# Kernel optimization log

Hardware: AMD Instinct MI355X
Metric: run time of the kernel (lower is better)

Reference implementation:

```python
"""Hybrid decoder block: parallel GLA + S5 token mixers merged by per-channel sigmoid gates, then a squared-ReLU MLP, with sandwich RMSNorm and Hymba-style meta tokens.

Inputs: x (BATCH, SEQ, D_MODEL) plus parameters (stacked with a leading DEPTH axis per layer; meta tokens shared).
Output: (BATCH, SEQ, D_MODEL).
"""
import jax, jax.numpy as jnp
from jax import lax
import numpy as np

D_MODEL = 1024
BATCH = 8
SEQ = 4096
DEPTH = 1

N_META = 16
CHUNK = 64
N_PAD = CHUNK - N_META
GLA_HEADS = 4
GLA_DK = 128
GLA_DV = 256
GLA_KEY = GLA_HEADS * GLA_DK
GLA_VAL = GLA_HEADS * GLA_DV
GATE_RANK = 16
GATE_TAU = 16.0
SSM_WIDTH = D_MODEL
SSM_GROUP = 16
SSM_GROUPS = SSM_WIDTH // SSM_GROUP
SSM_STATE = 64
D_FF = 4 * D_MODEL
EPS = 1e-6

Q_END = GLA_KEY
K_END = Q_END + GLA_KEY
V_END = K_END + GLA_VAL
R_END = V_END + GLA_VAL
A_END = R_END + GATE_RANK
U_END = A_END + SSM_WIDTH
G1_END = U_END + D_MODEL
IN_WIDTH = G1_END + D_MODEL


def rmsnorm(x, g):
    xf = x.astype(jnp.float32)
    ms = jnp.mean(xf * xf, axis=-1, keepdims=True)
    return (xf * lax.rsqrt(ms + EPS) * g.astype(jnp.float32)).astype(x.dtype)


def gla_chunked(q, k, v, log_a):
    """Causal gated linear attention. q,k,log_a: (B,P,H,DK); v: (B,P,H,DV); P % CHUNK == 0.
    S_t = diag(alpha_t) S_{t-1} + k_t^T v_t ; o_t = q_t S_t."""
    bsz, p, h, dk = q.shape
    dv = v.shape[-1]
    nc = p // CHUNK

    def to_chunks(t):
        return t.reshape(bsz, nc, CHUNK, h, t.shape[-1]).transpose(1, 0, 3, 2, 4)

    qc, kc, vc = to_chunks(q), to_chunks(k), to_chunks(v)
    b = jnp.cumsum(to_chunks(log_a).astype(jnp.float32), axis=3)
    b_ref = b[:, :, :, CHUNK // 2:CHUNK // 2 + 1, :]
    q_in = qc * jnp.exp(b - b_ref)
    k_in = kc * jnp.exp(b_ref - b)
    mask = jnp.tril(jnp.ones((CHUNK, CHUNK), dtype=bool))
    scores = jnp.where(mask, jnp.einsum('nbhid,nbhjd->nbhij', q_in, k_in), 0.0)
    o_intra = jnp.einsum('nbhij,nbhjv->nbhiv', scores, vc.astype(jnp.float32))

    b_last = b[:, :, :, -1:, :]
    q_inter = qc * jnp.exp(b)
    k_state = kc * jnp.exp(b_last - b)
    decay_chunk = jnp.exp(b_last[:, :, :, 0, :])

    def step(state, inp):
        qi, ks, vv, dc = inp
        o = jnp.einsum('bhid,bhdv->bhiv', qi, state)
        new_state = dc[..., None] * state + jnp.einsum('bhjd,bhjv->bhdv', ks, vv.astype(jnp.float32))
        return new_state, o

    s0 = jnp.zeros((bsz, h, dk, dv), jnp.float32)
    _, o_inter = lax.scan(step, s0, (q_inter, k_state, vc, decay_chunk))
    o = (o_intra + o_inter).transpose(1, 0, 3, 2, 4).reshape(bsz, p, h, dv)
    return o.astype(v.dtype)


def _complex_combine(e1, e2):
    a1r, a1i, b1r, b1i = e1
    a2r, a2i, b2r, b2i = e2
    return (a2r * a1r - a2i * a1i,
            a2r * a1i + a2i * a1r,
            a2r * b1r - a2i * b1i + b2r,
            a2r * b1i + a2i * b1r + b2i)


def s5_ssm(u, a_re, a_im, log_step, b_re, b_im, c_re, c_im, d_skip):
    """Grouped complex-diagonal S5 layer, ZOH discretised. u: (B,P,SSM_WIDTH) -> (B,P,SSM_WIDTH).
    x_t = Lbar x_{t-1} + Bbar u_t ; y_t = Re(C x_t) + D u_t (per group of 16 channels)."""
    bsz, p, _ = u.shape
    g, n, hg = SSM_GROUPS, SSM_STATE, SSM_GROUP
    ar = a_re.astype(jnp.float32)
    ai = a_im.astype(jnp.float32)
    dt = jnp.exp(log_step.astype(jnp.float32))[:, None]
    mag = jnp.exp(ar * dt)
    lam_re, lam_im = mag * jnp.cos(ai * dt), mag * jnp.sin(ai * dt)
    zr, zi = lam_re - 1.0, lam_im
    den = ar * ar + ai * ai
    fr = (zr * ar + zi * ai) / den
    fi = (zi * ar - zr * ai) / den
    br, bi = b_re.astype(jnp.float32), b_im.astype(jnp.float32)
    bb_re = fr[..., None] * br - fi[..., None] * bi
    bb_im = fr[..., None] * bi + fi[..., None] * br
    cr, ci = c_re.astype(jnp.float32), c_im.astype(jnp.float32)

    nc = p // CHUNK
    uc = u.reshape(bsz, nc, CHUNK, g, hg).transpose(1, 0, 2, 3, 4)
    lam_b_re = jnp.broadcast_to(lam_re, (bsz, CHUNK, g, n))
    lam_b_im = jnp.broadcast_to(lam_im, (bsz, CHUNK, g, n))

    def step(carry, u_blk):
        h_re, h_im = carry
        uf = u_blk.astype(jnp.float32)
        bu_re = jnp.einsum('bcgh,gnh->bcgn', uf, bb_re)
        bu_im = jnp.einsum('bcgh,gnh->bcgn', uf, bb_im)
        acc_re, acc_im, x_re, x_im = lax.associative_scan(
            _complex_combine, (lam_b_re, lam_b_im, bu_re, bu_im), axis=1)
        s_re = x_re + acc_re * h_re[:, None] - acc_im * h_im[:, None]
        s_im = x_im + acc_re * h_im[:, None] + acc_im * h_re[:, None]
        y = jnp.einsum('bcgn,ghn->bcgh', s_re, cr) - jnp.einsum('bcgn,ghn->bcgh', s_im, ci)
        return (s_re[:, -1], s_im[:, -1]), y

    carry0 = (jnp.zeros((bsz, g, n), jnp.float32), jnp.zeros((bsz, g, n), jnp.float32))
    _, y = lax.scan(step, carry0, uc)
    y = y.transpose(1, 0, 2, 3, 4).reshape(bsz, p, g * hg)
    return (y + d_skip.astype(jnp.float32) * u.astype(jnp.float32)).astype(u.dtype)


def setup_inputs(seed: int = 0) -> dict:
    key = jax.random.key(seed)
    ks = jax.random.split(key, 24)
    nrm = lambda k, shape, s: jax.random.normal(k, shape, jnp.float32) * s
    gain = lambda k, shape: 1.0 + 0.05 * jax.random.normal(k, shape, jnp.float32)
    L = DEPTH
    x = jax.random.normal(ks[0], (BATCH, SEQ, D_MODEL), jnp.float32)
    meta_tokens = nrm(ks[1], (N_META, D_MODEL), 1.0)
    g_mix_pre = gain(ks[2], (L, D_MODEL))
    w_in = nrm(ks[3], (L, D_MODEL, IN_WIDTH), D_MODEL ** -0.5)
    w_gate_up = nrm(ks[4], (L, GATE_RANK, GLA_KEY), GATE_RANK ** -0.5)
    b_gate = 1.0 + 0.5 * jax.random.normal(ks[5], (L, GLA_KEY), jnp.float32)
    gla_norm_g = gain(ks[6], (L, GLA_HEADS, GLA_DV))
    w_o_gla = nrm(ks[7], (L, GLA_VAL, D_MODEL), GLA_VAL ** -0.5)
    n_idx = jnp.arange(SSM_STATE, dtype=jnp.float32)
    a_re = -0.5 + 0.01 * jax.random.normal(ks[8], (L, SSM_GROUPS, SSM_STATE), jnp.float32)
    a_im = jnp.broadcast_to(jnp.pi * n_idx, (L, SSM_GROUPS, SSM_STATE)) + 0.0
    log_step = jax.random.uniform(ks[9], (L, SSM_GROUPS), jnp.float32,
                                  minval=float(np.log(1e-3)), maxval=float(np.log(1e-1)))
    b_re = nrm(ks[10], (L, SSM_GROUPS, SSM_STATE, SSM_GROUP), (2 * SSM_GROUP) ** -0.5)
    b_im = nrm(ks[11], (L, SSM_GROUPS, SSM_STATE, SSM_GROUP), (2 * SSM_GROUP) ** -0.5)
    c_re = nrm(ks[12], (L, SSM_GROUPS, SSM_GROUP, SSM_STATE), (2 * SSM_STATE) ** -0.5)
    c_im = nrm(ks[13], (L, SSM_GROUPS, SSM_GROUP, SSM_STATE), (2 * SSM_STATE) ** -0.5)
    d_skip = nrm(ks[14], (L, SSM_WIDTH), 1.0)
    w_glu = nrm(ks[15], (L, SSM_WIDTH, 2 * D_MODEL), SSM_WIDTH ** -0.5)
    b_glu = nrm(ks[16], (L, 2 * D_MODEL), 0.02)
    w_out = nrm(ks[17], (L, D_MODEL, D_MODEL), D_MODEL ** -0.5)
    g_mix_post = gain(ks[18], (L, D_MODEL))
    g_ffn_pre = gain(ks[19], (L, D_MODEL))
    w_ff1 = nrm(ks[20], (L, D_MODEL, D_FF), D_MODEL ** -0.5)
    w_ff2 = nrm(ks[21], (L, D_FF, D_MODEL), D_FF ** -0.5)
    g_ffn_post = gain(ks[22], (L, D_MODEL))
    return {"x": x, "meta_tokens": meta_tokens, "g_mix_pre": g_mix_pre, "w_in": w_in,
            "w_gate_up": w_gate_up, "b_gate": b_gate, "gla_norm_g": gla_norm_g, "w_o_gla": w_o_gla,
            "a_re": a_re, "a_im": a_im, "log_step": log_step, "b_re": b_re, "b_im": b_im,
            "c_re": c_re, "c_im": c_im, "d_skip": d_skip, "w_glu": w_glu, "b_glu": b_glu,
            "w_out": w_out, "g_mix_post": g_mix_post, "g_ffn_pre": g_ffn_pre, "w_ff1": w_ff1,
            "w_ff2": w_ff2, "g_ffn_post": g_ffn_post}


def reference(x, meta_tokens, g_mix_pre, w_in, w_gate_up, b_gate, gla_norm_g, w_o_gla,
              a_re, a_im, log_step, b_re, b_im, c_re, c_im, d_skip, w_glu, b_glu,
              w_out, g_mix_post, g_ffn_pre, w_ff1, w_ff2, g_ffn_post):
    bsz, seq, dm = x.shape
    meta = jnp.broadcast_to(meta_tokens.astype(x.dtype)[None], (bsz, N_META, dm))
    h = jnp.concatenate([meta, x], axis=1)
    p = N_PAD + N_META + seq

    def pad(t):
        return jnp.pad(t, ((0, 0), (N_PAD, 0), (0, 0)))

    def heads(t, d):
        return t.reshape(bsz, p, GLA_HEADS, d)

    for l in range(DEPTH):
        xn = rmsnorm(h, g_mix_pre[l])
        proj = xn @ w_in[l]
        q = proj[..., :Q_END]
        k = proj[..., Q_END:K_END]
        v = proj[..., K_END:V_END]
        r = proj[..., V_END:R_END]
        a_low = proj[..., R_END:A_END]
        u = proj[..., A_END:U_END]
        z_gla = proj[..., U_END:G1_END]
        z_ssm = proj[..., G1_END:]

        log_a = jax.nn.log_sigmoid((a_low @ w_gate_up[l] + b_gate[l]).astype(jnp.float32)) / GATE_TAU
        o = gla_chunked(heads(pad(q), GLA_DK) * (GLA_DK ** -0.5), heads(pad(k), GLA_DK),
                        heads(pad(v), GLA_DV), heads(pad(log_a), GLA_DK))[:, N_PAD:]
        o = rmsnorm(o, gla_norm_g[l]).reshape(bsz, N_META + seq, GLA_VAL) * jax.nn.silu(r)
        y_gla = o @ w_o_gla[l]

        y_s = s5_ssm(pad(u), a_re[l], a_im[l], log_step[l], b_re[l], b_im[l],
                     c_re[l], c_im[l], d_skip[l])[:, N_PAD:]
        g_s = jax.nn.gelu(y_s)
        glu = g_s @ w_glu[l] + b_glu[l]
        y_ssm = glu[..., :D_MODEL] * jax.nn.sigmoid(glu[..., D_MODEL:])

        mixed = jax.nn.sigmoid(z_gla) * y_gla + jax.nn.sigmoid(z_ssm) * y_ssm
        h = h + rmsnorm(mixed @ w_out[l], g_mix_post[l])

        hn = rmsnorm(h, g_ffn_pre[l])
        f = jnp.square(jax.nn.relu(hn @ w_ff1[l])) @ w_ff2[l]
        h = h + rmsnorm(f, g_ffn_post[l])

    return h[:, N_META:]
```

## Files before the change

kernel.hip:

```cpp
#include <hip/hip_runtime.h>
#include <cstdio>
#include <cstdint>

#ifndef PROBE_REP_MASK
#define PROBE_REP_MASK 0
#endif
#ifndef MK_N_LAUNCHES
#define MK_N_LAUNCHES 1
#endif

namespace pg8 {
#define PG8_LAS __attribute__((address_space(3)))
typedef unsigned short bf16_t;
typedef short bf16x8 __attribute__((ext_vector_type(8)));
typedef float f32x4 __attribute__((ext_vector_type(4)));
typedef float f32x2 __attribute__((ext_vector_type(2)));
typedef unsigned u32x4 __attribute__((ext_vector_type(4)));
constexpr int BM = 256, BK = 64, HALF = 128, HTB = HALF * BK * 2, STAGE_BYTES = 8 * HTB, NXCD = 8, WGM = 8;

__host__ __device__ __forceinline__ int lds_byte(int r, int c) { const int st = (r >> 4) * 2 + (c >> 5), rr = r & 15, cc = c & 31, ob = rr * 64 + cc * 2; return st * 1024 + (ob ^ (((ob >> 9) & 1) << 5)); }
__host__ __device__ __forceinline__ void stage_rc(int b, int& R, int& C) { const int st = b / 1024, sb = b % 1024, swz = sb ^ (((sb >> 9) & 1) << 5); R = (st >> 1) * 16 + swz / 64; C = (st & 1) * 32 + (swz % 64) / 2; }
__host__ __device__ __forceinline__ int perm32(int rho) { const int n = rho >> 4, i = rho & 15; return 8 * (i >> 2) + 4 * n + (i & 3); }

struct Unit { int pm, pn; };
struct Gemm { const bf16_t* A; const bf16_t* Bt; int lda, ldb, K, tstepB_rows; };

struct StaticOrder {
    int nM, nN, nwg, G, c;
    __host__ __device__ void init(int M, int N, int G_, int c_) { nM = M / BM; nN = N / BM; nwg = nM * nN; G = G_; c = c_; }
    __host__ __device__ bool next(int i, Unit& u) const {
        const long L = (long)i * G + c; if (L >= nwg) return false;
        int wgid = (int)L; { const int q = nwg / NXCD, r = nwg % NXCD, xcd = wgid % NXCD, off = wgid / NXCD; wgid = (xcd < r ? xcd * (q + 1) : r * (q + 1) + (xcd - r) * q) + off; }
        const int nig = WGM * nN, gid = wgid / nig, fm = gid * WGM, gsz = (nM - fm) < WGM ? (nM - fm) : WGM;
        u.pm = fm + ((wgid % nig) % gsz); u.pn = (wgid % nig) / gsz; return true;
    }
};
struct GroupOrder {
    int G, c;
    __host__ __device__ bool next(int i, Unit& u) const { const int L = i * G + c; if (L >= 512) return false; u.pm = L; u.pn = L >> 3; return true; }
};

__device__ __forceinline__ unsigned cvt_pk_bf16(float lo, float hi) { unsigned r; asm volatile("v_cvt_pk_bf16_f32 %0, %1, %2" : "=v"(r) : "v"(lo), "v"(hi)); return r; }
__device__ __forceinline__ float bflo(unsigned w) { return __uint_as_float(w << 16); }
__device__ __forceinline__ float bfhi(unsigned w) { return __uint_as_float(w & 0xffff0000u); }
__device__ __forceinline__ float sigmoidf_(float x) { return __builtin_amdgcn_rcpf(1.0f + __expf(-x)); }
__device__ __forceinline__ float logsigf_(float x) { return fminf(x, 0.f) - log1pf(__expf(-fabsf(x))); }
__device__ __forceinline__ float gelu_tanh(float x) { const float z = 0.7978845608028654f * (x + 0.044715f * x * x * x); return x * __builtin_amdgcn_rcpf(1.0f + __expf(-2.0f * z)); }
__device__ __forceinline__ u32x4 pack8(const f32x4& a, const f32x4& b) { u32x4 w; w.x = cvt_pk_bf16(a[0], a[1]); w.y = cvt_pk_bf16(a[2], a[3]); w.z = cvt_pk_bf16(b[0], b[1]); w.w = cvt_pk_bf16(b[2], b[3]); return w; }

struct EpiF32 {
    static constexpr bool PERM = false;
    float* C; int ldc;
    __device__ __forceinline__ void operator()(const f32x4 (&acc)[2][2][4][2], const Unit& u, int wr, int wc, int fr, int fq) const {
        const int row0 = u.pm * BM + wr * 64 + fr, col0 = u.pn * BM + wc * 32 + 4 * fq;
#pragma unroll
        for (int ai = 0; ai < 2; ++ai)
#pragma unroll
            for (int m = 0; m < 4; ++m) { float* rowp = C + (size_t)(row0 + ai * HALF + m * 16) * ldc + col0;
#pragma unroll
                for (int bj = 0; bj < 2; ++bj)
#pragma unroll
                    for (int n = 0; n < 2; ++n) *(f32x4*)(rowp + bj * HALF + n * 16) = acc[ai][bj][m][n]; }
    }
};
struct EpiIn {
    static constexpr bool PERM = true;
    bf16_t *Q, *K, *V, *SR, *UH, *SZG, *SZS, *LA; const float* b_gate;
    template <int KIND>
    __device__ __forceinline__ void run(const f32x4 (&acc)[2][2][4][2], bf16_t* base, int ld, int row0, int col0) const {
#pragma unroll
        for (int bj = 0; bj < 2; ++bj) {
            const int c = col0 + bj * HALF;
            f32x4 b0 = (f32x4){0.f, 0.f, 0.f, 0.f}, b1 = b0;
            if (KIND == 5) { b0 = *(const f32x4*)(b_gate + c); b1 = *(const f32x4*)(b_gate + c + 4); }
#pragma unroll
            for (int ai = 0; ai < 2; ++ai)
#pragma unroll
                for (int m = 0; m < 4; ++m) {
                    const int row = row0 + ai * HALF + m * 16;
                    f32x4 v0 = acc[ai][bj][m][0], v1 = acc[ai][bj][m][1];
                    if (KIND == 0) { v0 = v0 * 0.08838834764831845f; v1 = v1 * 0.08838834764831845f; }
                    if (KIND == 2) {
#pragma unroll
                        for (int j = 0; j < 4; ++j) { v0[j] = v0[j] * sigmoidf_(v0[j]); v1[j] = v1[j] * sigmoidf_(v1[j]); } }
                    if (KIND == 4) {
#pragma unroll
                        for (int j = 0; j < 4; ++j) { v0[j] = sigmoidf_(v0[j]); v1[j] = sigmoidf_(v1[j]); } }
                    if (KIND == 5) {
#pragma unroll
                        for (int j = 0; j < 4; ++j) { v0[j] = logsigf_(v0[j] + b0[j]) * 0.0625f; v1[j] = logsigf_(v1[j] + b1[j]) * 0.0625f; } }
                    bf16_t* p = (KIND == 3) ? base + ((size_t)((c >> 4) * 2048 + (row >> 4)) * 384 + (row & 15) * 16 + (c & 15))
                                            : base + ((size_t)row * ld + c);
                    *(u32x4*)p = pack8(v0, v1);
                }
        }
    }
    __device__ __forceinline__ void operator()(const f32x4 (&acc)[2][2][4][2], const Unit& u, int wr, int wc, int fr, int fq) const {
        const int pn = u.pn; const int row0 = u.pm * BM + wr * 64 + fr, cw = wc * 32 + 8 * fq;
        if (pn < 2)       run<0>(acc, Q, 512, row0, pn * 256 + cw);
        else if (pn < 4)  run<1>(acc, K, 512, row0, (pn - 2) * 256 + cw);
        else if (pn < 8)  run<1>(acc, V, 1024, row0, (pn - 4) * 256 + cw);
        else if (pn < 12) run<2>(acc, SR, 1024, row0, (pn - 8) * 256 + cw);
        else if (pn < 16) run<3>(acc, UH, 0, row0, (pn - 12) * 256 + cw);
        else if (pn < 20) run<4>(acc, SZG, 1024, row0, (pn - 16) * 256 + cw);
        else if (pn < 24) run<4>(acc, SZS, 1024, row0, (pn - 20) * 256 + cw);
        else              run<5>(acc, LA, 512, row0, (pn - 24) * 256 + cw);
    }
};
struct EpiE {
    static constexpr bool PERM = true;
    bf16_t* UH;
    __device__ __forceinline__ void operator()(const f32x4 (&acc)[2][2][4][2], const Unit& u, int wr, int wc, int fr, int fq) const {
        const int row0 = u.pm * BM + wr * 64 + fr, col0 = 256 + wc * 32 + 8 * fq;
#pragma unroll
        for (int ai = 0; ai < 2; ++ai)
#pragma unroll
            for (int m = 0; m < 4; ++m) *(u32x4*)(UH + (size_t)(row0 + ai * HALF + m * 16) * 384 + col0) = pack8(acc[ai][0][m][0], acc[ai][0][m][1]);
    }
};
struct EpiS {
    static constexpr bool PERM = true;
    bf16_t* GS;
    __device__ __forceinline__ void operator()(const f32x4 (&acc)[2][2][4][2], const Unit& u, int wr, int wc, int fr, int fq) const {
        const int g = u.pn; const int rg0 = (u.pm & 7) * BM + wr * 64 + fr;
        bf16_t* base = GS + ((size_t)(rg0 * 16 + wc * 2 + (fq >> 1)) * 1024 + g * 16 + (fq & 1) * 8);
#pragma unroll
        for (int ai = 0; ai < 2; ++ai)
#pragma unroll
            for (int m = 0; m < 4; ++m) {
#pragma unroll
                for (int bj = 0; bj < 2; ++bj) {
                    f32x4 v0 = acc[ai][bj][m][0], v1 = acc[ai][bj][m][1];
#pragma unroll
                    for (int j = 0; j < 4; ++j) { v0[j] = gelu_tanh(v0[j]); v1[j] = gelu_tanh(v1[j]); }
                    *(u32x4*)(base + (size_t)(ai * HALF + m * 16) * 16384 + bj * 8192) = pack8(v0, v1); }
                asm volatile("" ::: "memory"); }
    }
};
struct EpiYG {
    static constexpr bool PERM = true;
    const bf16_t* SZG; bf16_t* YG;
    __device__ __forceinline__ void operator()(const f32x4 (&acc)[2][2][4][2], const Unit& u, int wr, int wc, int fr, int fq) const {
        const int row0 = u.pm * BM + wr * 64 + fr, col0 = u.pn * BM + wc * 32 + 8 * fq;
#pragma unroll
        for (int ai = 0; ai < 2; ++ai)
#pragma unroll
            for (int m = 0; m < 4; ++m)
#pragma unroll
                for (int bj = 0; bj < 2; ++bj) { const size_t off = (size_t)(row0 + ai * HALF + m * 16) * 1024 + col0 + bj * HALF;
                    const u32x4 z = *(const u32x4*)(SZG + off); f32x4 v0 = acc[ai][bj][m][0], v1 = acc[ai][bj][m][1];
                    v0[0] *= bflo(z.x); v0[1] *= bfhi(z.x); v0[2] *= bflo(z.y); v0[3] *= bfhi(z.y); v1[0] *= bflo(z.z); v1[1] *= bfhi(z.z); v1[2] *= bflo(z.w); v1[3] *= bfhi(z.w);
                    *(u32x4*)(YG + off) = pack8(v0, v1); }
    }
};
struct EpiGlu {
    static constexpr bool PERM = true;
    const bf16_t *YG, *SZS; bf16_t* MIX; const float* b_glu;
    __device__ __forceinline__ void operator()(const f32x4 (&acc)[2][2][4][2], const Unit& u, int wr, int wc, int fr, int fq) const {
        const int row0 = u.pm * BM + wr * 64 + fr, c = u.pn * HALF + wc * 32 + 8 * fq;
        const f32x4 bv0 = *(const f32x4*)(b_glu + c), bv1 = *(const f32x4*)(b_glu + c + 4), bg0 = *(const f32x4*)(b_glu + 1024 + c), bg1 = *(const f32x4*)(b_glu + 1024 + c + 4);
#pragma unroll
        for (int ai = 0; ai < 2; ++ai)
#pragma unroll
            for (int m = 0; m < 4; ++m) { const size_t off = (size_t)(row0 + ai * HALF + m * 16) * 1024 + c;
                const u32x4 y = *(const u32x4*)(YG + off), z = *(const u32x4*)(SZS + off);
                f32x4 v0 = acc[ai][0][m][0] + bv0, v1 = acc[ai][0][m][1] + bv1, g0 = acc[ai][1][m][0] + bg0, g1 = acc[ai][1][m][1] + bg1;
#pragma unroll
                for (int j = 0; j < 4; ++j) { v0[j] *= sigmoidf_(g0[j]); v1[j] *= sigmoidf_(g1[j]); }
                v0[0] = bflo(y.x) + bflo(z.x) * v0[0]; v0[1] = bfhi(y.x) + bfhi(z.x) * v0[1]; v0[2] = bflo(y.y) + bflo(z.y) * v0[2]; v0[3] = bfhi(y.y) + bfhi(z.y) * v0[3];
                v1[0] = bflo(y.z) + bflo(z.z) * v1[0]; v1[1] = bfhi(y.z) + bfhi(z.z) * v1[1]; v1[2] = bflo(y.w) + bflo(z.w) * v1[2]; v1[3] = bfhi(y.w) + bfhi(z.w) * v1[3];
                *(u32x4*)(MIX + off) = pack8(v0, v1); }
    }
};
struct EpiRelu2 {
    static constexpr bool PERM = true;
    bf16_t* O; int ldc;
    __device__ __forceinline__ void operator()(const f32x4 (&acc)[2][2][4][2], const Unit& u, int wr, int wc, int fr, int fq) const {
        const int row0 = u.pm * BM + wr * 64 + fr, col0 = u.pn * BM + wc * 32 + 8 * fq;
#pragma unroll
        for (int ai = 0; ai < 2; ++ai)
#pragma unroll
            for (int m = 0; m < 4; ++m)
#pragma unroll
                for (int bj = 0; bj < 2; ++bj) { f32x4 v0 = acc[ai][bj][m][0], v1 = acc[ai][bj][m][1];
#pragma unroll
                    for (int j = 0; j < 4; ++j) { const float a = fmaxf(v0[j], 0.f), b = fmaxf(v1[j], 0.f); v0[j] = a * a; v1[j] = b * b; }
                    *(u32x4*)(O + (size_t)(row0 + ai * HALF + m * 16) * ldc + col0 + bj * HALF) = pack8(v0, v1); }
    }
};

template <class Epi, class Sched, bool ALIGN_EPI>
__device__ __forceinline__ void gemm_phase(PG8_LAS unsigned char* lds, const Gemm g, const Sched& S, const Epi& E, const int wid  ) {
    int lane_ = (int)__builtin_amdgcn_mbcnt_hi(~0u, __builtin_amdgcn_mbcnt_lo(~0u, 0u)); asm volatile("" : "+v"(lane_));
    const int lane = lane_, tid = wid * 64 + lane, wr = wid >> 2, wc = wid & 3, fr = lane & 15, fq = lane >> 4;
    const int nt = g.K / BK;
    unsigned voffA[2], voffB[2];
#pragma unroll
    for (int i = 0; i < 2; ++i) { int R, C; stage_rc(tid * 16 + i * 8192, R, C); const int Rb = Epi::PERM ? ((R & ~31) + perm32(R & 31)) : R;
        voffA[i] = (unsigned)(R * g.lda + C) * 2u; voffB[i] = (unsigned)(Rb * g.ldb + C) * 2u; }
    const size_t kstep = (size_t)(BK * 2);
    const size_t hstepA = (size_t)HALF * g.lda * 2, hstepB = (size_t)HALF * g.ldb * 2;
    const size_t tstepA = 2 * hstepA, tstepB = (size_t)g.tstepB_rows * g.ldb * 2;
    const unsigned ldsw = (unsigned)wid * 1024u;
    const int aoff = lds_byte(wr * 64 + fr, fq * 8), boff = lds_byte(wc * 32 + fr, fq * 8);
#define PG8_SA(b, h) (((b) * 2 + (h)) * HTB)
#define PG8_SB(b, h) ((4 + (b) * 2 + (h)) * HTB)
#define PG8_STAGE(bufoff, gbase, voff) do { _Pragma("unroll") for (int _i = 0; _i < 2; ++_i) \
        __builtin_amdgcn_global_load_lds((const unsigned*)((const char*)(gbase) + (voff)[_i]), (PG8_LAS unsigned*)(lds + (bufoff) + ldsw + _i * 8192), 16, 0, 0); } while (0)
#define PG8_LDA(dst, b, h) do { _Pragma("unroll") for (int m = 0; m < 4; ++m) _Pragma("unroll") for (int k = 0; k < 2; ++k) dst[m][k] = *(const PG8_LAS bf16x8*)(lds + PG8_SA(b, h) + aoff + m * 2048 + k * 1024); } while (0)
#define PG8_LDB(dst, b, h) do { _Pragma("unroll") for (int n = 0; n < 2; ++n) _Pragma("unroll") for (int k = 0; k < 2; ++k) dst[n][k] = *(const PG8_LAS bf16x8*)(lds + PG8_SB(b, h) + boff + n * 2048 + k * 1024); } while (0)
#define PG8_MMA(ai, bj, At, Bt) do { __builtin_amdgcn_s_setprio(1); _Pragma("unroll") for (int m = 0; m < 4; ++m) _Pragma("unroll") for (int n = 0; n < 2; ++n) _Pragma("unroll") for (int k = 0; k < 2; ++k) \
        acc[ai][bj][m][n] = __builtin_amdgcn_mfma_f32_16x16x32_bf16(Bt[n][k], At[m][k], acc[ai][bj][m][n], 0, 0, 0); __builtin_amdgcn_s_setprio(0); } while (0)
#define PG8_WAIT_V(n) asm volatile("s_waitcnt vmcnt(" #n ")" ::: "memory")
#define PG8_WAIT_L(n) asm volatile("s_waitcnt lgkmcnt(" #n ")" ::: "memory")
#define PG8_BAR __builtin_amdgcn_s_barrier()
#define PG8_SCHED __builtin_amdgcn_sched_barrier(0)
    Unit cur, nxt; int ui = 0;
    if (!S.next(0, cur)) return;
    f32x4 acc[2][2][4][2];
#pragma unroll
    for (int a = 0; a < 2; ++a)
#pragma unroll
        for (int b = 0; b < 2; ++b)
#pragma unroll
            for (int m = 0; m < 4; ++m)
#pragma unroll
                for (int n = 0; n < 2; ++n) acc[a][b][m][n] = (f32x4){0.f, 0.f, 0.f, 0.f};
    bf16x8 At[4][2], B0[2][2], B1[2][2];
    const char* cA = (const char*)g.A + (size_t)cur.pm * tstepA; const char* cB = (const char*)g.Bt + (size_t)cur.pn * tstepB;
    PG8_STAGE(PG8_SB(0, 0), cB, voffB); PG8_STAGE(PG8_SB(0, 1), cB + hstepB, voffB); PG8_STAGE(PG8_SA(0, 0), cA, voffA); PG8_STAGE(PG8_SA(0, 1), cA + hstepA, voffA);
    if (wr == 1) PG8_BAR;
    PG8_WAIT_V(2); PG8_BAR;
    PG8_STAGE(PG8_SB(1, 0), cB + kstep, voffB); PG8_STAGE(PG8_SA(1, 0), cA + kstep, voffA); PG8_STAGE(PG8_SB(1, 1), cB + hstepB + kstep, voffB);
    PG8_WAIT_V(6); PG8_BAR;
    for (;;) {
        const bool has_next = S.next(ui + 1, nxt);
        const char* nA = has_next ? (const char*)g.A + (size_t)nxt.pm * tstepA : cA; const char* nB = has_next ? (const char*)g.Bt + (size_t)nxt.pn * tstepB : cB;
        for (int t = 0; t < nt; t += 2) {
            const bool last = (t == nt - 2);
            const char* a1 = cA + (size_t)(t + 1) * kstep;
            const char* a2 = last ? nA : cA + (size_t)(t + 2) * kstep; const char* b2 = last ? nB : cB + (size_t)(t + 2) * kstep;
            const char* a3 = a2 + kstep; const char* b3 = b2 + kstep;
            PG8_LDB(B0, 0, 0); PG8_LDB(B1, 0, 1); PG8_SCHED; PG8_LDA(At, 0, 0); PG8_STAGE(PG8_SA(1, 1), a1 + hstepA, voffA);
            PG8_WAIT_V(8); PG8_WAIT_L(0); PG8_BAR; PG8_MMA(0, 0, At, B0); PG8_MMA(0, 1, At, B1); PG8_BAR; PG8_SCHED;
            PG8_LDA(At, 0, 1); PG8_STAGE(PG8_SB(0, 0), b2, voffB); PG8_STAGE(PG8_SB(0, 1), b2 + hstepB, voffB); PG8_STAGE(PG8_SA(0, 0), a2, voffA);
            PG8_WAIT_V(8); PG8_WAIT_L(0); PG8_BAR; PG8_MMA(1, 0, At, B0); PG8_MMA(1, 1, At, B1); PG8_BAR; PG8_SCHED;
            PG8_LDB(B0, 1, 0); PG8_LDB(B1, 1, 1); PG8_SCHED; PG8_LDA(At, 1, 0); PG8_STAGE(PG8_SA(0, 1), a2 + hstepA, voffA);
            PG8_WAIT_V(8); PG8_WAIT_L(0); PG8_BAR; PG8_MMA(0, 0, At, B0); PG8_MMA(0, 1, At, B1); PG8_BAR; PG8_SCHED;
            PG8_LDA(At, 1, 1); PG8_STAGE(PG8_SB(1, 0), b3, voffB); PG8_STAGE(PG8_SB(1, 1), b3 + hstepB, voffB); PG8_STAGE(PG8_SA(1, 0), a3, voffA);
            PG8_WAIT_V(8); PG8_WAIT_L(0); PG8_BAR; PG8_MMA(1, 0, At, B0); PG8_MMA(1, 1, At, B1); PG8_BAR; PG8_SCHED;
        }
        if constexpr (ALIGN_EPI) { if (wr == 0) PG8_BAR; }
        { int le = (int)__builtin_amdgcn_mbcnt_hi(~0u, __builtin_amdgcn_mbcnt_lo(~0u, 0u)); asm volatile("" : "+v"(le)); E(acc, cur, wr, wc, le & 15, le >> 4); }
        if (!has_next) break;
#pragma unroll
        for (int a = 0; a < 2; ++a)
#pragma unroll
            for (int b = 0; b < 2; ++b)
#pragma unroll
                for (int m = 0; m < 4; ++m)
#pragma unroll
                    for (int n = 0; n < 2; ++n) acc[a][b][m][n] = (f32x4){0.f, 0.f, 0.f, 0.f};
        cur = nxt; cA = nA; cB = nB; ++ui;
        if constexpr (ALIGN_EPI) { if (wr == 1) PG8_BAR; }
    }
    PG8_WAIT_V(0);
    if constexpr (!ALIGN_EPI) { if (wr == 0) PG8_BAR; }
    PG8_BAR;
#undef PG8_SA
#undef PG8_SB
#undef PG8_STAGE
#undef PG8_LDA
#undef PG8_LDB
#undef PG8_MMA
#undef PG8_WAIT_V
#undef PG8_WAIT_L
#undef PG8_BAR
#undef PG8_SCHED
}
}

constexpr int NWAVES = 8;
constexpr int BATCH = 8, SEQ = 4096, D = 1024, M = BATCH * SEQ, NMETA = 16;
constexpr int NH = 4, DKH = 128, DVH = 256, GKEY = 512, GVAL = 1024, RANK = 16;
constexpr int SG = 64, SHG = 16, SN = 64, FF = 4096, IN_W = 6160, NIN = 6656;
constexpr int SRC_A = 3072, SRC_U = 3088;
constexpr float EPS = 1e-6f;
constexpr int N_LAUNCHES = MK_N_LAUNCHES;
constexpr int N_PHASES = 11;

constexpr size_t MiB = 1u << 20;
constexpr size_t WS_CTL = 0, CTL_ZERO_BYTES = 1 * MiB;
constexpr size_t WS_SMALL = 1 * MiB;
constexpr size_t WS_WIN = 2 * MiB, WS_WO = 15 * MiB, WS_WGLU = 17 * MiB, WS_WOUT = 21 * MiB, WS_WFF1 = 23 * MiB, WS_WFF2 = 31 * MiB;
constexpr size_t WS_TZ = 39 * MiB;
constexpr size_t WS_MS = 51 * MiB;
constexpr size_t WS_XN = 56 * MiB;
constexpr size_t WS_Q = 120 * MiB, WS_K = 152 * MiB, WS_V = 184 * MiB, WS_SR = 248 * MiB, WS_LA = 312 * MiB, WS_UH = 344 * MiB;
constexpr size_t WS_GS = 120 * MiB;
constexpr size_t WS_YG = 184 * MiB;
constexpr size_t WS_MIX = 248 * MiB;
constexpr size_t WS_T = 312 * MiB;
constexpr size_t WS_F1 = 120 * MiB;
constexpr size_t WS_T2 = 376 * MiB;
constexpr size_t WS_DS = 440 * MiB;
constexpr size_t WS_END = 504 * MiB;
constexpr size_t SM_KM = 0;
constexpr size_t SM_VM = SM_KM + 16 * 512 * 4;
constexpr size_t SM_AL = SM_VM + 16 * 1024 * 4;
constexpr size_t SM_UM = SM_AL + 16 * 16 * 4;
constexpr size_t SM_L16 = SM_UM + 16 * 1024 * 4;
constexpr size_t SM_END = SM_L16 + 64 * 64 * 2 * 4;
static_assert(SM_END <= MiB, "small region");
constexpr int CW_BAR = 4096;

constexpr int RING_BYTES = 139264;
constexpr int LDSCTL_OFF = RING_BYTES, MISC_OFF = LDSCTL_OFF + 320;
constexpr int LDS_BYTES = 147456;

#define GAS __attribute__((address_space(1)))
#define LAS __attribute__((address_space(3)))
typedef unsigned short bf16;
typedef unsigned v4u __attribute__((ext_vector_type(4)));
typedef unsigned v2u __attribute__((ext_vector_type(2)));
typedef float f32x4 __attribute__((ext_vector_type(4)));
typedef float f32x16 __attribute__((ext_vector_type(16)));
typedef short bf16x8 __attribute__((ext_vector_type(8)));
#define LDS_WAIT() asm volatile("s_waitcnt lgkmcnt(0)" ::: "memory")
#define VM_WAIT() asm volatile("s_waitcnt vmcnt(0)" ::: "memory")
__device__ __forceinline__ unsigned f2bf(float f) { unsigned u = __builtin_bit_cast(unsigned, f); return (u + 0x7fffu + ((u >> 16) & 1u)) >> 16; }
__device__ __forceinline__ unsigned pk2(float lo, float hi) { return f2bf(lo) | (f2bf(hi) << 16); }
__device__ __forceinline__ float bf2f(bf16 b) { return __uint_as_float((unsigned)b << 16); }

#define XB_TMO      128
#define XB_XCNT(j)  (256  + 64 * (j))
#define XB_XSUB(j)  (1280 + 64 * (j))
#define XB_XGEN(j)  (2304 + 64 * (j))
#define XB_TOP      3328
#define XB_TOPGEN   3392
#define XCD_BAR_WORDS 3456
#define XB_SPIN_CAP (1u << 18)
__device__ __forceinline__ unsigned xb_ld(unsigned* p)              { return __hip_atomic_load(p, __ATOMIC_RELAXED, __HIP_MEMORY_SCOPE_AGENT); }
__device__ __forceinline__ unsigned xb_add(unsigned* p, unsigned v) { return __hip_atomic_fetch_add(p, v, __ATOMIC_RELAXED, __HIP_MEMORY_SCOPE_AGENT); }
__device__ __forceinline__ unsigned xb_xcc_id() { return (unsigned)__builtin_amdgcn_s_getreg((3 << 11) | 20) & 0xFu; }
#define XB_SPIN(cond, bar) do { unsigned _sp = 0; while (cond) { __builtin_amdgcn_s_sleep(1); \
    if ((++_sp & 255u) == 0u) { if (xb_ld(&(bar)[XB_TMO])) break; if (_sp > XB_SPIN_CAP) { atomicAdd(&(bar)[XB_TMO], 1u); break; } } } } while (0)
struct XcdBarrier { unsigned* bar; unsigned x; volatile LAS unsigned* st; };
__device__ __forceinline__ XcdBarrier xcd_barrier_post(unsigned* bar, volatile LAS unsigned* st, bool t0) {
    XcdBarrier b; b.bar = bar; b.x = xb_xcc_id(); b.st = st;
    if (t0) (void)xb_add(&bar[XB_XCNT(b.x)], 1u);
    return b;
}
__device__ __forceinline__ void xcd_barrier_complete(unsigned* bar, unsigned x, unsigned& nloc, unsigned& nx) {
    const unsigned G = gridDim.x * gridDim.y * gridDim.z;
    unsigned sum, cnt, mine, sp = 0u;
    for (;;) {
        sum = 0u; cnt = 0u; mine = 0u;
#pragma unroll
        for (unsigned j = 0; j < 16; ++j) { const unsigned c = xb_ld(&bar[XB_XCNT(j)]); sum += c; cnt += (c > 0u) ? 1u : 0u; mine = (j == x) ? c : mine; }
        if (sum == G) break;
        __builtin_amdgcn_s_sleep(1);
        if ((++sp & 255u) == 0u) { if (xb_ld(&bar[XB_TMO])) break; if (sp > XB_SPIN_CAP) { atomicAdd(&bar[XB_TMO], 1u); break; } }
    }
    nloc = mine > 0u ? mine : 1u; nx = cnt > 0u ? cnt : 1u;
}
__device__ __forceinline__ void xcd_barrier(const XcdBarrier& b, bool t0) {
    asm volatile("s_waitcnt vmcnt(0)" ::: "memory");
    __syncthreads();
    if (t0) {
        unsigned* bar = b.bar;
        __builtin_amdgcn_s_waitcnt(0);
        unsigned nloc = b.st[0], nx = b.st[1];
        if (nloc == 0u) { xcd_barrier_complete(bar, b.x, nloc, nx); b.st[0] = nloc; b.st[1] = nx; }
        const unsigned old = xb_add(&bar[XB_XSUB(b.x)], 1u);
        const unsigned gen = old / nloc;
        if (old + 1u == (gen + 1u) * nloc) {
            __builtin_amdgcn_fence(__ATOMIC_RELEASE, "agent");
            asm volatile("s_waitcnt vmcnt(0)" ::: "memory");
            const unsigned og = xb_add(&bar[XB_TOP], 1u);
            const unsigned tg = og / nx;
            if (og + 1u == (tg + 1u) * nx) xb_add(&bar[XB_TOPGEN], 1u);
            else XB_SPIN(xb_ld(&bar[XB_TOPGEN]) == tg, bar);
            __builtin_amdgcn_fence(__ATOMIC_ACQUIRE, "agent");
            xb_add(&bar[XB_XGEN(b.x)], 1u);
            asm volatile("s_waitcnt vmcnt(0)" ::: "memory");
        } else {
            XB_SPIN(xb_ld(&bar[XB_XGEN(b.x)]) == gen, bar);
            __builtin_amdgcn_fence(__ATOMIC_ACQUIRE, "agent");
            asm volatile("s_waitcnt vmcnt(0)" ::: "memory");
        }
    }
    __syncthreads();
}

struct Args { const float* in[24]; float* out; unsigned char* ws; int ph_lo, ph_hi, li, pad; };

__device__ __forceinline__ int launder_idx(int i) { asm volatile("" : "+s"(i)); return i; }
__device__ __forceinline__ float wave_sum(float v) {
#pragma unroll
    for (int o = 1; o < 64; o <<= 1) v += __shfl_xor(v, o);
    return v;
}

__device__ __forceinline__ void p0_transpose_item(const float* W, int ldw, int src_col0, int K, bf16* WT, int dst_row0, LAS float* scr, int kb, int lane) {
    const int k0 = 64 * kb;
#pragma unroll 8
    for (int i = 0; i < 32; ++i) { const int kk = 2 * i + (lane >> 5); scr[kk * 33 + (lane & 31)] = W[(size_t)(k0 + kk) * ldw + src_col0 + (lane & 31)]; }
    LDS_WAIT(); asm volatile("" ::: "memory");
    const int c = lane & 7;
#pragma unroll
    for (int j = 0; j < 4; ++j) { const int n = (lane >> 3) + 8 * j; const LAS float* s = scr + (8 * c) * 33 + n;
        v4u o; o.x = pk2(s[0 * 33], s[1 * 33]); o.y = pk2(s[2 * 33], s[3 * 33]); o.z = pk2(s[4 * 33], s[5 * 33]); o.w = pk2(s[6 * 33], s[7 * 33]);
        *(GAS v4u*)(WT + (size_t)(dst_row0 + n) * K + k0 + 8 * c) = o; }
    LDS_WAIT(); asm volatile("" ::: "memory");
}
__device__ __forceinline__ void rms_row_to_bf16(const float* xrow, const float* gain, bf16* orow, int lane) {
    const GAS f32x4* xr = (const GAS f32x4*)xrow + lane; const GAS f32x4* gr = (const GAS f32x4*)gain + lane;
    f32x4 v[4]; float s = 0.f;
#pragma unroll
    for (int j = 0; j < 4; ++j) { v[j] = xr[64 * j]; s += (v[j].x * v[j].x + v[j].y * v[j].y) + (v[j].z * v[j].z + v[j].w * v[j].w); }
    const float rs = 1.0f / sqrtf(wave_sum(s) * (1.f / 1024.f) + EPS);
    GAS unsigned long long* o8 = (GAS unsigned long long*)orow + lane;
#pragma unroll
    for (int j = 0; j < 4; ++j) { const f32x4 g = gr[64 * j];
        o8[64 * j] = (unsigned long long)pk2(v[j].x * rs * g.x, v[j].y * rs * g.y) | ((unsigned long long)pk2(v[j].z * rs * g.z, v[j].w * rs * g.w) << 32); }
}
struct cpx { float r, i; };
__device__ __forceinline__ cpx cmul(cpx a, cpx b) { return cpx{a.r * b.r - a.i * b.i, a.r * b.i + a.i * b.r}; }

namespace gla {
typedef short s16x4 __attribute__((ext_vector_type(4)));
typedef short v4i16_t __attribute__((ext_vector_type(4)));
constexpr int QP = 136, XP = 160, VP = 288, PP = 72, OP = 264;
constexpr int O_QE = 0, O_B = 17408, O_KI = O_B + 33792, O_KX = O_KI + 17408, O_V = O_KX + 64 * XP * 2, O_P = O_V + 64 * VP * 2, O_DK = O_P + 64 * PP * 2, O_TOT = O_DK + 512, O_END = O_TOT + 2048;
static_assert(O_END <= RING_BYTES, "gla lds");
__device__ __forceinline__ s16x4 tr4(const LAS unsigned char* p) { return __builtin_bit_cast(s16x4, __builtin_amdgcn_ds_read_tr16_b64_v4i16((LAS v4i16_t*)p)); }
__device__ __forceinline__ bf16x8 cat8(s16x4 a, s16x4 b) { return __builtin_shufflevector(a, b, 0, 1, 2, 3, 4, 5, 6, 7); }

struct Pref { unsigned la[8]; v4u k[2], q[2], v[4]; };
template <bool WANT_O>
__device__ __forceinline__ void prefetch(Pref& pf, const bf16* __restrict__ Qg, const bf16* __restrict__ Kg, const bf16* __restrict__ LAg, const bf16* __restrict__ Vg, int m0, int h, int tid) {
    const int kc = tid & 127, tq = tid >> 7;
    const bf16* lp = LAg + (size_t)(m0 + 16 * tq) * GKEY + h * DKH + kc;
#pragma unroll
    for (int i = 0; i < 8; ++i) pf.la[i] = (unsigned)lp[(size_t)(2 * i) * GKEY] | ((unsigned)lp[(size_t)(2 * i + 1) * GKEY] << 16);
#pragma unroll
    for (int i = 0; i < 2; ++i) { const size_t o = (size_t)(m0 + (tid >> 4) + 32 * i) * GKEY + h * DKH + (tid & 15) * 8;
        pf.k[i] = *(const GAS v4u*)(Kg + o); if (WANT_O) pf.q[i] = *(const GAS v4u*)(Qg + o); }
#pragma unroll
    for (int j = 0; j < 4; ++j) pf.v[j] = *(const GAS v4u*)(Vg + (size_t)(m0 + (tid >> 5) + 16 * j) * GVAL + h * DVH + (tid & 31) * 8);
}

template <bool WANT_O>
__device__ __forceinline__ void chunk(LAS unsigned char* lds, const bf16* __restrict__ Qg, const bf16* __restrict__ Kg, const bf16* __restrict__ LAg, const bf16* __restrict__ Vg,
                                      const bf16* __restrict__ SRg, const float* __restrict__ gn, bf16* __restrict__ OG, int m0, int m0n, int h, f32x16 (&S)[4], Pref& pf, float& dsum,
                                      int tid, int wid, int lane) {
    LAS bf16* QE = (LAS bf16*)(lds + O_QE); LAS float* Bm = (LAS float*)(lds + O_B); LAS bf16* OT = (LAS bf16*)(lds + O_B); LAS bf16* KI = (LAS bf16*)(lds + O_KI);
    LAS bf16* KX = (LAS bf16*)(lds + O_KX); LAS bf16* Vs = (LAS bf16*)(lds + O_V); LAS bf16* P = (LAS bf16*)(lds + O_P);
    LAS float* DKs = (LAS float*)(lds + O_DK); LAS float* TOT = (LAS float*)(lds + O_TOT);
    const int kc = tid & 127, tq = tid >> 7;
    float c16[16];
    { float run = 0.f;
#pragma unroll
      for (int i = 0; i < 8; ++i) { run += pg8::bflo(pf.la[i]); c16[2 * i] = run; run += pg8::bfhi(pf.la[i]); c16[2 * i + 1] = run; }
      TOT[tq * 128 + kc] = run; }
    LDS_WAIT(); __builtin_amdgcn_s_barrier(); asm volatile("" ::: "memory");
    { const float t0 = TOT[kc], t1 = TOT[128 + kc], t2 = TOT[256 + kc], t3 = TOT[384 + kc];
      const float off = tq == 0 ? 0.f : (tq == 1 ? t0 : (tq == 2 ? t0 + t1 : t0 + t1 + t2));
      if (tq == 0) dsum += (t0 + t1) + (t2 + t3);
#pragma unroll
      for (int i = 0; i < 16; ++i) Bm[(16 * tq + i) * 128 + kc] = off + c16[i]; }
#pragma unroll
    for (int j = 0; j < 4; ++j) *(LAS v4u*)(Vs + ((tid >> 5) + 16 * j) * VP + (tid & 31) * 8) = pf.v[j];
    LDS_WAIT(); __builtin_amdgcn_s_barrier(); asm volatile("" ::: "memory");
    { const int kblk = (tid & 15) * 8, b16 = kblk & ~15, p0 = b16 + ((kblk & 8) ? 4 : 0), p1 = b16 + ((kblk & 8) ? 12 : 8);
#pragma unroll
      for (int i = 0; i < 2; ++i) { const int t = (tid >> 4) + 32 * i;
        const f32x4 b0 = *(const LAS f32x4*)(Bm + t * 128 + kblk), b1 = *(const LAS f32x4*)(Bm + t * 128 + kblk + 4);
        float e[8], r[8];
#pragma unroll
        for (int j = 0; j < 4; ++j) { e[j] = __expf(b0[j]); e[4 + j] = __expf(b1[j]); }
#pragma unroll
        for (int j = 0; j < 8; ++j) r[j] = __builtin_amdgcn_rcpf(e[j]);
        const v4u kw = pf.k[i];
        const float k0 = pg8::bflo(kw.x) * r[0], k1 = pg8::bfhi(kw.x) * r[1], k2 = pg8::bflo(kw.y) * r[2], k3 = pg8::bfhi(kw.y) * r[3];
        const float k4 = pg8::bflo(kw.z) * r[4], k5 = pg8::bfhi(kw.z) * r[5], k6 = pg8::bflo(kw.w) * r[6], k7 = pg8::bfhi(kw.w) * r[7];
        const unsigned w0 = pk2(k0, k1), w1 = pk2(k2, k3), w2 = pk2(k4, k5), w3 = pk2(k6, k7);
        *(LAS v4u*)(KX + t * XP + kblk) = (v4u){w0, w1, w2, w3};
        if (WANT_O) {
            *(LAS v2u*)(KI + t * QP + p0) = (v2u){w0, w1}; *(LAS v2u*)(KI + t * QP + p1) = (v2u){w2, w3};
            const v4u qw = pf.q[i];
            const unsigned q0 = pk2(pg8::bflo(qw.x) * e[0], pg8::bfhi(qw.x) * e[1]), q1 = pk2(pg8::bflo(qw.y) * e[2], pg8::bfhi(qw.y) * e[3]);
            const unsigned q2 = pk2(pg8::bflo(qw.z) * e[4], pg8::bfhi(qw.z) * e[5]), q3 = pk2(pg8::bflo(qw.w) * e[6], pg8::bfhi(qw.w) * e[7]);
            *(LAS v2u*)(QE + t * QP + p0) = (v2u){q0, q1}; *(LAS v2u*)(QE + t * QP + p1) = (v2u){q2, q3};
        } }
      if (tid < 16) { const f32x4 l0 = *(const LAS f32x4*)(Bm + 63 * 128 + 8 * tid), l1 = *(const LAS f32x4*)(Bm + 63 * 128 + 8 * tid + 4);
        *(LAS f32x4*)(DKs + 8 * tid) = (f32x4){__expf(l0[0]), __expf(l0[1]), __expf(l0[2]), __expf(l0[3])};
        *(LAS f32x4*)(DKs + 8 * tid + 4) = (f32x4){__expf(l1[0]), __expf(l1[1]), __expf(l1[2]), __expf(l1[3])}; } }
    if (m0n >= 0) prefetch<WANT_O>(pf, Qg, Kg, LAg, Vg, m0n, h, tid);
    LDS_WAIT(); __builtin_amdgcn_s_barrier(); asm volatile("" ::: "memory");
    const int fr = lane & 15, fq = lane >> 4, r = lane & 31, hh = lane >> 5, v0 = 32 * wid;
    const int trq = (lane & 15) >> 2, trp = lane & 3, blk = (lane >> 4) & 1;
    if (WANT_O) {
#pragma unroll
        for (int rep = 0; rep < 2; ++rep) {
            const int idx = wid + 8 * rep;
            if (idx < 10) {
                const int ti = idx >= 6 ? 3 : (idx >= 3 ? 2 : (idx >= 1 ? 1 : 0)), si = idx - (ti * (ti + 1)) / 2;
                pg8::f32x4 acc = (pg8::f32x4){0.f, 0.f, 0.f, 0.f};
#pragma unroll
                for (int ks = 0; ks < 4; ++ks) {
                    const bf16x8 a = *(const LAS bf16x8*)(QE + (16 * ti + fr) * QP + 32 * ks + 8 * fq);
                    const bf16x8 b = *(const LAS bf16x8*)(KI + (16 * si + fr) * QP + 32 * ks + 8 * fq);
                    acc = __builtin_amdgcn_mfma_f32_16x16x32_bf16(a, b, acc, 0, 0, 0);
                }
                const int s = 16 * si + fr;
#pragma unroll
                for (int rg = 0; rg < 4; ++rg) { const int t = 16 * ti + 4 * fq + rg; P[t * PP + s] = (bf16)f2bf(s <= t ? acc[rg] : 0.f); }
            }
        }
        LDS_WAIT(); __builtin_amdgcn_s_barrier(); asm volatile("" ::: "memory");
    }
    bf16x8 vf[4];
    { const LAS unsigned char* vb = (const LAS unsigned char*)Vs + (8 * hh + trq) * (VP * 2) + (v0 + 16 * blk + 4 * trp) * 2;
#pragma unroll
      for (int ks = 0; ks < 4; ++ks) vf[ks] = cat8(tr4(vb + (16 * ks) * (VP * 2)), tr4(vb + (16 * ks + 4) * (VP * 2))); }
    f32x16 o[2];
    if (WANT_O) {
#pragma unroll
        for (int tt = 0; tt < 2; ++tt) {
#pragma unroll
            for (int j = 0; j < 16; ++j) o[tt][j] = 0.f;
#pragma unroll
            for (int ks = 0; ks < 4; ++ks) if (tt == 1 || ks < 2) {
                const bf16x8 a = *(const LAS bf16x8*)(P + (32 * tt + r) * PP + 16 * ks + 8 * hh);
                o[tt] = __builtin_amdgcn_mfma_f32_32x32x16_bf16(a, vf[ks], o[tt], 0, 0, 0);
            }
        }
#pragma unroll
        for (int kt = 0; kt < 4; ++kt)
#pragma unroll
            for (int s2 = 0; s2 < 2; ++s2) {
                v4u bw; bw.x = pk2(S[kt][8 * s2 + 0], S[kt][8 * s2 + 1]); bw.y = pk2(S[kt][8 * s2 + 2], S[kt][8 * s2 + 3]);
                bw.z = pk2(S[kt][8 * s2 + 4], S[kt][8 * s2 + 5]); bw.w = pk2(S[kt][8 * s2 + 6], S[kt][8 * s2 + 7]);
                const bf16x8 bfr = __builtin_bit_cast(bf16x8, bw);
#pragma unroll
                for (int tt = 0; tt < 2; ++tt) {
                    const bf16x8 a = *(const LAS bf16x8*)(QE + (32 * tt + r) * QP + 32 * kt + 16 * s2 + 8 * hh);
                    o[tt] = __builtin_amdgcn_mfma_f32_32x32x16_bf16(a, bfr, o[tt], 0, 0, 0);
                }
            }
    }
    { const LAS unsigned char* kb = (const LAS unsigned char*)KX + (8 * hh + trq) * (XP * 2) + (16 * blk + 4 * trp) * 2;
#pragma unroll
      for (int kt = 0; kt < 4; ++kt) {
#pragma unroll
        for (int ks = 0; ks < 4; ++ks) {
            const bf16x8 a = cat8(tr4(kb + (16 * ks) * (XP * 2) + 64 * kt), tr4(kb + (16 * ks + 4) * (XP * 2) + 64 * kt));
            S[kt] = __builtin_amdgcn_mfma_f32_32x32x16_bf16(a, vf[ks], S[kt], 0, 0, 0);
        }
#pragma unroll
        for (int g4 = 0; g4 < 4; ++g4) { const f32x4 d4 = *(const LAS f32x4*)(DKs + 32 * kt + 8 * g4 + 4 * hh);
#pragma unroll
            for (int e = 0; e < 4; ++e) S[kt][4 * g4 + e] *= d4[e]; }
      } }
    if (WANT_O) {
#pragma unroll
        for (int tt = 0; tt < 2; ++tt)
#pragma unroll
            for (int j = 0; j < 16; ++j) OT[(32 * tt + (j & 3) + 8 * (j >> 2) + 4 * hh) * OP + v0 + r] = (bf16)f2bf(o[tt][j]);
        LDS_WAIT(); __builtin_amdgcn_s_barrier(); asm volatile("" ::: "memory");
        const int t = tid >> 3, part = tid & 7;
        v4u ow[4], sw[4]; float q = 0.f;
        const size_t gbase = (size_t)(m0 + t) * GVAL + h * DVH + part * 8;
#pragma unroll
        for (int j = 0; j < 4; ++j) { sw[j] = *(const GAS v4u*)(SRg + gbase + 64 * j); ow[j] = *(const LAS v4u*)(OT + t * OP + part * 8 + 64 * j); }
#pragma unroll
        for (int j = 0; j < 4; ++j) { const float a0 = pg8::bflo(ow[j].x), a1 = pg8::bfhi(ow[j].x), a2 = pg8::bflo(ow[j].y), a3 = pg8::bfhi(ow[j].y), a4 = pg8::bflo(ow[j].z), a5 = pg8::bfhi(ow[j].z), a6 = pg8::bflo(ow[j].w), a7 = pg8::bfhi(ow[j].w);
            q += (a0 * a0 + a1 * a1) + (a2 * a2 + a3 * a3) + (a4 * a4 + a5 * a5) + (a6 * a6 + a7 * a7); }
        q += __shfl_xor(q, 1); q += __shfl_xor(q, 2); q += __shfl_xor(q, 4);
        const float rs = 1.0f / sqrtf(q * (1.f / 256.f) + EPS);
#pragma unroll
        for (int j = 0; j < 4; ++j) { const f32x4 g0 = *(const GAS f32x4*)(gn + h * DVH + part * 8 + 64 * j), g1 = *(const GAS f32x4*)(gn + h * DVH + part * 8 + 64 * j + 4);
            v4u w;
            w.x = pk2(pg8::bflo(ow[j].x) * rs * g0[0] * pg8::bflo(sw[j].x), pg8::bfhi(ow[j].x) * rs * g0[1] * pg8::bfhi(sw[j].x));
            w.y = pk2(pg8::bflo(ow[j].y) * rs * g0[2] * pg8::bflo(sw[j].y), pg8::bfhi(ow[j].y) * rs * g0[3] * pg8::bfhi(sw[j].y));
            w.z = pk2(pg8::bflo(ow[j].z) * rs * g1[0] * pg8::bflo(sw[j].z), pg8::bfhi(ow[j].z) * rs * g1[1] * pg8::bfhi(sw[j].z));
            w.w = pk2(pg8::bflo(ow[j].w) * rs * g1[2] * pg8::bflo(sw[j].w), pg8::bfhi(ow[j].w) * rs * g1[3] * pg8::bfhi(sw[j].w));
            *(GAS v4u*)(OG + gbase + 64 * j) = w; }
    }
}

__device__ __forceinline__ void meta_state(LAS unsigned char* lds, const float* KM, const float* VM, const float* AL, const float* wgu, const float* bgate, int h, f32x16 (&S)[4], int tid, int wid, int lane) {
    LAS float* LM = (LAS float*)lds;
    LAS float* KS = (LAS float*)(lds + 8192);
    const int kc = tid & 127, part = tid >> 7;
#pragma unroll
    for (int i = 0; i < 4; ++i) { const int s = 4 * part + i; float z = bgate[h * DKH + kc];
#pragma unroll
        for (int rr = 0; rr < RANK; ++rr) z += AL[s * RANK + rr] * wgu[rr * GKEY + h * DKH + kc];
        LM[s * 128 + kc] = pg8::logsigf_(z) * 0.0625f; }
    LDS_WAIT(); __syncthreads();
    if (part == 0) { float suf = 0.f;
        for (int s = 15; s >= 0; --s) { KS[s * 128 + kc] = KM[s * GKEY + h * DKH + kc] * __expf(suf); suf += LM[s * 128 + kc]; } }
    LDS_WAIT(); __syncthreads();
    const int r = lane & 31, hh = lane >> 5, v0 = 32 * wid;
    float vm[16];
#pragma unroll
    for (int s = 0; s < 16; ++s) vm[s] = VM[s * GVAL + h * DVH + v0 + r];
#pragma unroll
    for (int kt = 0; kt < 4; ++kt)
#pragma unroll
        for (int j = 0; j < 16; ++j) { const int k = 32 * kt + (j & 3) + 8 * (j >> 2) + 4 * hh; float a = 0.f;
#pragma unroll
            for (int s = 0; s < 16; ++s) a += KS[s * 128 + k] * vm[s];
            S[kt][j] = a; }
    LDS_WAIT(); __syncthreads();
}
}

__global__ void __launch_bounds__(NWAVES * 64, 2) fwd_kernel(Args args) {
    extern __shared__ __attribute__((aligned(16))) unsigned char lds_raw[];
    LAS unsigned char* lds = (LAS unsigned char*)lds_raw;
    volatile LAS unsigned* MISC = (volatile LAS unsigned*)(lds + MISC_OFF);
    const int G = gridDim.x; const int bx = blockIdx.x; const int vcu = (G % 8 == 0) ? (bx % 8) * (G / 8) + bx / 8 : bx;
    const int wave = __builtin_amdgcn_readfirstlane((int)threadIdx.x >> 6);
#define LANE_ID() ((int)__builtin_amdgcn_mbcnt_hi(~0u, __builtin_amdgcn_mbcnt_lo(~0u, 0u)))
#define T0() (wave == 0 && LANE_ID() == 0)
#define PHASE_IDS() int lane_ = LANE_ID(); asm volatile("" : "+v"(lane_)); const int lane = lane_, tid = wave * 64 + lane; const int gw = vcu * NWAVES + wave, NGW = G * NWAVES; (void)tid; (void)gw; (void)NGW
    unsigned char* ws = args.ws;
    unsigned* ctl = (unsigned*)(ws + WS_CTL);
#define INP(i) (args.in[launder_idx(i)])
#define x_in INP(0)
#define meta_tokens INP(1)
#define g_mix_pre INP(2)
#define w_in INP(3)
#define w_gate_up INP(4)
#define b_gate INP(5)
#define gla_norm_g INP(6)
#define w_o_gla INP(7)
#define a_re INP(8)
#define a_im INP(9)
#define log_step INP(10)
#define b_re INP(11)
#define b_im INP(12)
#define c_re INP(13)
#define c_im INP(14)
#define d_skip INP(15)
#define w_glu INP(16)
#define b_glu INP(17)
#define w_out INP(18)
#define g_mix_post INP(19)
#define g_ffn_pre INP(20)
#define w_ff1 INP(21)
#define w_ff2 INP(22)
#define g_ffn_post INP(23)
    float* out = args.out;
    bf16* WT_in = (bf16*)(ws + WS_WIN); bf16* WT_o = (bf16*)(ws + WS_WO); bf16* WT_glu = (bf16*)(ws + WS_WGLU); bf16* WT_out = (bf16*)(ws + WS_WOUT);
    bf16* WT_ff1 = (bf16*)(ws + WS_WFF1); bf16* WT_ff2 = (bf16*)(ws + WS_WFF2); bf16* TZ = (bf16*)(ws + WS_TZ); bf16* MS = (bf16*)(ws + WS_MS);
    bf16* XN = (bf16*)(ws + WS_XN); bf16* OG = XN; bf16* HN = XN;
    bf16* Qb = (bf16*)(ws + WS_Q); bf16* Kb = (bf16*)(ws + WS_K); bf16* Vb = (bf16*)(ws + WS_V); bf16* SR = (bf16*)(ws + WS_SR); bf16* LAb = (bf16*)(ws + WS_LA); bf16* UH = (bf16*)(ws + WS_UH);
    bf16* GS = (bf16*)(ws + WS_GS); bf16* YG = (bf16*)(ws + WS_YG); bf16* MIX = (bf16*)(ws + WS_MIX); float* T1 = (float*)(ws + WS_T);
    bf16* F1 = (bf16*)(ws + WS_F1); float* T2 = (float*)(ws + WS_T2);
    bf16* SZG = (bf16*)out; bf16* SZS = (bf16*)out + (size_t)M * D;
    float* KM = (float*)(ws + WS_SMALL + SM_KM); float* VM = (float*)(ws + WS_SMALL + SM_VM); float* AL = (float*)(ws + WS_SMALL + SM_AL);
    float* UM = (float*)(ws + WS_SMALL + SM_UM); float* L16 = (float*)(ws + WS_SMALL + SM_L16);
    float* DS = (float*)(ws + WS_DS); float* DD = (float*)(ws + WS_DS + 32 * MiB);

    for (int u = wave * 64 + LANE_ID(); u < (LDS_BYTES - LDSCTL_OFF) / 4; u += NWAVES * 64) ((LAS unsigned*)(lds + LDSCTL_OFF))[u] = 0u;
    __syncthreads();
    XcdBarrier bar; bar.bar = ctl + CW_BAR; bar.x = 0; bar.st = nullptr;
    if (N_LAUNCHES == 1) bar = xcd_barrier_post(ctl + CW_BAR, MISC + 8, T0());
    const int lo = args.ph_lo, hi = args.ph_hi;
#define IN(k) (lo <= (k) && (k) < hi)
#define SEAM(k) do { if (IN(k) && IN((k) + 1)) xcd_barrier(bar, T0()); } while (0)

    if (IN(0)) for (int rep_ = 0; rep_ <= ((PROBE_REP_MASK >> 0) & 1); ++rep_) {
        PHASE_IDS();
        if (vcu < 41) {
            LAS float* XNM = (LAS float*)lds;
            LAS float* PART = (LAS float*)(lds + 65536);
#pragma unroll
            for (int rr = 0; rr < 2; ++rr) { const int row = 2 * wave + rr;
                const GAS f32x4* xr = (const GAS f32x4*)(meta_tokens + (size_t)row * D) + lane; const GAS f32x4* gr = (const GAS f32x4*)g_mix_pre + lane;
                f32x4 v[4]; float s = 0.f;
#pragma unroll
                for (int j = 0; j < 4; ++j) { v[j] = xr[64 * j]; s += (v[j].x * v[j].x + v[j].y * v[j].y) + (v[j].z * v[j].z + v[j].w * v[j].w); }
                const float rs = 1.0f / sqrtf(wave_sum(s) * (1.f / 1024.f) + EPS);
#pragma unroll
                for (int j = 0; j < 4; ++j) { const f32x4 g = gr[64 * j]; *(LAS f32x4*)(XNM + row * 1024 + 4 * lane + 256 * j) = (f32x4){v[j].x * rs * g.x, v[j].y * rs * g.y, v[j].z * rs * g.z, v[j].w * rs * g.w}; } }
            LDS_WAIT(); __syncthreads();
            const int it = vcu; int src, ncol; float* dst; int dld, dcol;
            if (it < 8)       { src = 512 + 64 * it;          ncol = 64; dst = KM; dld = 512;  dcol = 64 * it; }
            else if (it < 24) { src = 1024 + 64 * (it - 8);   ncol = 64; dst = VM; dld = 1024; dcol = 64 * (it - 8); }
            else if (it == 24){ src = SRC_A;                  ncol = 16; dst = AL; dld = 16;   dcol = 0; }
            else              { src = SRC_U + 64 * (it - 25); ncol = 64; dst = UM; dld = 1024; dcol = 64 * (it - 25); }
            float acc[16];
#pragma unroll
            for (int rr = 0; rr < 16; ++rr) acc[rr] = 0.f;
            const bool colok = lane < ncol;
            for (int k4 = 0; k4 < 32; ++k4) { const int k = 128 * wave + 4 * k4;
                float wv[4];
#pragma unroll
                for (int e = 0; e < 4; ++e) wv[e] = colok ? w_in[(size_t)(k + e) * IN_W + src + lane] : 0.f;
#pragma unroll
                for (int rr = 0; rr < 16; ++rr) { const f32x4 xv = *(const LAS f32x4*)(XNM + rr * 1024 + k); acc[rr] += (xv.x * wv[0] + xv.y * wv[1]) + (xv.z * wv[2] + xv.w * wv[3]); } }
#pragma unroll
            for (int rr = 0; rr < 16; ++rr) PART[(wave * 16 + rr) * 64 + lane] = acc[rr];
            LDS_WAIT(); __syncthreads();
#pragma unroll
            for (int e = 0; e < 2; ++e) { const int idx = tid + 512 * e, rr = idx >> 6, col = idx & 63; float s = 0.f;
#pragma unroll
                for (int w = 0; w < 8; ++w) s += PART[(w * 16 + rr) * 64 + col];
                if (col < ncol) dst[rr * dld + dcol + col] = s; }
            LDS_WAIT(); __syncthreads();
        }
        LAS float* scr = (LAS float*)(lds + wave * 16384);
        constexpr int I_IN = 192 * 16, I_O = 32 * 16, I_GLU = 64 * 16, I_OUT = 32 * 16, I_FF1 = 128 * 16, I_FF2 = 32 * 64;
        constexpr int I_WA = 8 * 128, I_SSM = 64 * 16, I_XN = M;
        constexpr int NITEMS = I_IN + I_O + I_GLU + I_OUT + I_FF1 + I_FF2 + I_WA + I_SSM + I_XN;
        for (int it = gw; it < NITEMS; it += NGW) {
            int r = it;
            if (r < I_IN) { const int rb = r >> 4, kb = r & 15, d0 = 32 * rb; p0_transpose_item(w_in, IN_W, d0 < 3072 ? d0 : d0 + 16, D, WT_in, d0, scr, kb, lane); continue; } r -= I_IN;
            if (r < I_O) { const int rb = r >> 4, kb = r & 15; p0_transpose_item(w_o_gla, D, 32 * rb, GVAL, WT_o, 32 * rb, scr, kb, lane); continue; } r -= I_O;
            if (r < I_GLU) { const int rb = r >> 4, kb = r & 15, d0 = 32 * rb, pn = d0 >> 8, wi = d0 & 255;
                p0_transpose_item(w_glu, 2 * D, wi < 128 ? 128 * pn + wi : 1024 + 128 * pn + (wi - 128), D, WT_glu, d0, scr, kb, lane); continue; } r -= I_GLU;
            if (r < I_OUT) { const int rb = r >> 4, kb = r & 15; p0_transpose_item(w_out, D, 32 * rb, D, WT_out, 32 * rb, scr, kb, lane); continue; } r -= I_OUT;
            if (r < I_FF1) { const int rb = r >> 4, kb = r & 15; p0_transpose_item(w_ff1, FF, 32 * rb, D, WT_ff1, 32 * rb, scr, kb, lane); continue; } r -= I_FF1;
            if (r < I_FF2) { const int rb = r >> 6, kb = r & 63; p0_transpose_item(w_ff2, D, 32 * rb, FF, WT_ff2, 32 * rb, scr, kb, lane); continue; } r -= I_FF2;
            if (r < I_WA) {
                const int nb = r >> 7, kb = r & 127, n = 64 * nb + lane;
                float wg[16];
#pragma unroll
                for (int rr = 0; rr < 16; ++rr) wg[rr] = w_gate_up[rr * GKEY + n];
                float o8[8];
#pragma unroll
                for (int e = 0; e < 8; ++e) { const float* wr_ = w_in + (size_t)(8 * kb + e) * IN_W + SRC_A; float s = 0.f;
#pragma unroll
                    for (int rr = 0; rr < 16; ++rr) s += wr_[rr] * wg[rr];
                    o8[e] = s; }
                *(GAS v4u*)(WT_in + (size_t)(6144 + n) * D + 8 * kb) = (v4u){pk2(o8[0], o8[1]), pk2(o8[2], o8[3]), pk2(o8[4], o8[5]), pk2(o8[6], o8[7])};
                continue; } r -= I_WA;
            if (r < I_SSM) {
                const int g = r >> 4, d = r & 15, n = lane;
                LAS float* BBr = scr;
                LAS float* BBi = scr + 1024;
                LAS float* LDr = scr + 2048;
                LAS float* LDi = scr + 2112;
                const float ar = a_re[g * SN + n], ai = a_im[g * SN + n], dt = expf(log_step[g]);
                const float mag = expf(ar * dt), lr = mag * cosf(ai * dt), li = mag * sinf(ai * dt);
                const float zr = lr - 1.0f, zi = li, den = ar * ar + ai * ai, fre = (zr * ar + zi * ai) / den, fim = (zi * ar - zr * ai) / den;
                float bbr[16], bbi[16];
#pragma unroll
                for (int j = 0; j < 16; ++j) { const float br = b_re[(g * SN + n) * SHG + j], bi = b_im[(g * SN + n) * SHG + j];
                    bbr[j] = fre * br - fim * bi; bbi[j] = fre * bi + fim * br; BBr[n * 16 + j] = bbr[j]; BBi[n * 16 + j] = bbi[j]; }
                auto powl = [&](int p) { const float mg = expf((float)p * (ar * dt)), an = (float)p * (ai * dt); return cpx{mg * cosf(an), mg * sinf(an)}; };
                const cpx wd = powl(d), wd1 = powl(d + 1), w15 = powl(15 - d);
                LDr[n] = wd.r; LDi[n] = wd.i;
                LDS_WAIT(); asm volatile("" ::: "memory");
                {
                    const int i = lane >> 2, j0 = (lane & 3) * 4; float a4[4] = {0.f, 0.f, 0.f, 0.f};
                    for (int nn = 0; nn < SN; ++nn) { const cpx c = cpx{c_re[(g * SHG + i) * SN + nn], c_im[(g * SHG + i) * SN + nn]}; const cpx cw = cmul(c, cpx{LDr[nn], LDi[nn]});
#pragma unroll
                        for (int e = 0; e < 4; ++e) a4[e] += cw.r * BBr[nn * 16 + j0 + e] - cw.i * BBi[nn * 16 + j0 + e]; }
                    if (d == 0) {
#pragma unroll
                        for (int e = 0; e < 4; ++e) if (i == j0 + e) a4[e] += d_skip[g * SHG + i]; }
                    const v2u val = (v2u){pk2(a4[0], a4[1]), pk2(a4[2], a4[3])}, zero = (v2u){0u, 0u};
                    for (int t = d; t < 16; ++t) *(GAS v2u*)(TZ + (size_t)(g * 256 + 16 * t + i) * 384 + 16 * (t - d) + j0) = val;
                    if (d >= 1) for (int t = 0; t + d < 16; ++t) *(GAS v2u*)(TZ + (size_t)(g * 256 + 16 * t + i) * 384 + 16 * (t + d) + j0) = zero;
                }
                for (int i = 0; i < 16; ++i) { const cpx c = cpx{c_re[(g * SHG + i) * SN + n], c_im[(g * SHG + i) * SN + n]}; const cpx cl = cmul(c, wd1);
                    TZ[(size_t)(g * 256 + 16 * d + i) * 384 + 256 + n] = (bf16)f2bf(cl.r); TZ[(size_t)(g * 256 + 16 * d + i) * 384 + 320 + n] = (bf16)f2bf(-cl.i); }
                { unsigned pr[8], pi[8];
#pragma unroll
                    for (int j = 0; j < 16; j += 2) { const cpx v0 = cmul(w15, cpx{bbr[j], bbi[j]}), v1 = cmul(w15, cpx{bbr[j + 1], bbi[j + 1]}); pr[j >> 1] = pk2(v0.r, v1.r); pi[j >> 1] = pk2(v0.i, v1.i); }
                    GAS v4u* p0 = (GAS v4u*)(MS + (size_t)(g * 128 + n) * 256 + 16 * d); p0[0] = (v4u){pr[0], pr[1], pr[2], pr[3]}; p0[1] = (v4u){pr[4], pr[5], pr[6], pr[7]};
                    GAS v4u* p1 = (GAS v4u*)(MS + (size_t)(g * 128 + 64 + n) * 256 + 16 * d); p1[0] = (v4u){pi[0], pi[1], pi[2], pi[3]}; p1[1] = (v4u){pi[4], pi[5], pi[6], pi[7]}; }
                if (d == 0) { const cpx w16 = powl(16); L16[(g * SN + n) * 2] = w16.r; L16[(g * SN + n) * 2 + 1] = w16.i; }
                LDS_WAIT(); asm volatile("" ::: "memory");
                continue; } r -= I_SSM;
            rms_row_to_bf16(x_in + (size_t)r * D, g_mix_pre, XN + (size_t)r * D, lane);
        }
    }
    SEAM(0);

    if (IN(1)) for (int rep_ = 0; rep_ <= ((PROBE_REP_MASK >> 1) & 1); ++rep_) {
        pg8::Gemm g{XN, WT_in, D, D, D, 256}; pg8::StaticOrder S; S.init(M, NIN, G, bx);
        pg8::EpiIn E{Qb, Kb, Vb, SR, UH, SZG, SZS, LAb, b_gate};
        pg8::gemm_phase<pg8::EpiIn, pg8::StaticOrder, true>(lds, g, S, E, wave);
    }
    SEAM(1);

    if (IN(2)) for (int rep_ = 0; rep_ <= ((PROBE_REP_MASK >> 2) & 1); ++rep_) {
        { pg8::Gemm g{UH, MS, 384, 256, 256, 128}; pg8::GroupOrder S{G, bx};
          pg8::EpiE E{UH};
          pg8::gemm_phase<pg8::EpiE, pg8::GroupOrder, true>(lds, g, S, E, wave); }
        PHASE_IDS();
        { const int u = vcu & 255, bh = u >> 3, seg = u & 7;
            if (seg < 7) {
                const int b = bh >> 2, h = bh & 3, mf = b * SEQ + seg * 512;
                f32x16 S[4];
#pragma unroll
                for (int kt = 0; kt < 4; ++kt)
#pragma unroll
                    for (int j = 0; j < 16; ++j) S[kt][j] = 0.f;
                float dsum = 0.f; gla::Pref pf;
                gla::prefetch<false>(pf, Qb, Kb, LAb, Vb, mf, h, tid);
                for (int c = 0; c < 8; ++c)
                    gla::chunk<false>(lds, Qb, Kb, LAb, Vb, SR, nullptr, OG, mf + 64 * c, c < 7 ? mf + 64 * (c + 1) : -1, h, S, pf, dsum, tid, wave, lane);
                float* ds = DS + (size_t)(bh * 7 + seg) * (16 * 2048);
#pragma unroll
                for (int kt = 0; kt < 4; ++kt)
#pragma unroll
                    for (int g4 = 0; g4 < 4; ++g4) *(GAS f32x4*)(ds + ((kt * 4 + g4) * 512 + tid) * 4) = (f32x4){S[kt][4 * g4], S[kt][4 * g4 + 1], S[kt][4 * g4 + 2], S[kt][4 * g4 + 3]};
                if (tid < 128) DD[(bh * 7 + seg) * 128 + tid] = dsum;
            }
        }
        __syncthreads();
    }
    SEAM(2);

    if (IN(3)) {
        PHASE_IDS();
        {
            LAS bf16* EL = (LAS bf16*)lds;
#pragma unroll
            for (int pp = 0; pp < 2; ++pp) { const int p = (2 * vcu + pp) & 511, b = p >> 6, g = p & 63; const bf16* src = UH + (size_t)(g * 2048 + b * 256) * 384 + 256;
                for (int idx = tid; idx < 256 * 16; idx += 512) { const int c = idx >> 4, pc = idx & 15; *(LAS v4u*)(EL + (pp * 256 + c) * 128 + pc * 8) = *(const GAS v4u*)(src + (size_t)c * 384 + pc * 8); } }
            LDS_WAIT(); __syncthreads();
            if (wave < 2) {
                const int p = (2 * vcu + wave) & 511, g = p & 63, n = lane;
                float hr = 0.f, hi_ = 0.f;
                {
                    const bf16* m0p = MS + (size_t)(g * 128 + n) * 256; const bf16* m1p = MS + (size_t)(g * 128 + 64 + n) * 256;
                    for (int kb = 0; kb < 32; ++kb) { const v4u a = *(const GAS v4u*)(m0p + 8 * kb), c4 = *(const GAS v4u*)(m1p + 8 * kb);
                        const float* up = UM + (kb >> 1) * D + g * SHG + (kb & 1) * 8;
                        const f32x4 u0 = *(const GAS f32x4*)up, u1 = *(const GAS f32x4*)(up + 4);
                        hr += (pg8::bflo(a.x) * u0[0] + pg8::bfhi(a.x) * u0[1]) + (pg8::bflo(a.y) * u0[2] + pg8::bfhi(a.y) * u0[3]) + (pg8::bflo(a.z) * u1[0] + pg8::bfhi(a.z) * u1[1]) + (pg8::bflo(a.w) * u1[2] + pg8::bfhi(a.w) * u1[3]);
                        hi_ += (pg8::bflo(c4.x) * u0[0] + pg8::bfhi(c4.x) * u0[1]) + (pg8::bflo(c4.y) * u0[2] + pg8::bfhi(c4.y) * u0[3]) + (pg8::bflo(c4.z) * u1[0] + pg8::bfhi(c4.z) * u1[1]) + (pg8::bflo(c4.w) * u1[2] + pg8::bfhi(c4.w) * u1[3]); }
                }
                const float lr = L16[(g * SN + n) * 2], li = L16[(g * SN + n) * 2 + 1];
                LAS bf16* el = EL + wave * 256 * 128 + n;
#pragma unroll 8
                for (int c = 0; c < 256; ++c) { const float er = bf2f(el[c * 128]), ei = bf2f(el[c * 128 + 64]);
                    el[c * 128] = (bf16)f2bf(hr); el[c * 128 + 64] = (bf16)f2bf(hi_);
                    const float nr = lr * hr - li * hi_ + er, ni = lr * hi_ + li * hr + ei; hr = nr; hi_ = ni; }
            }
            LDS_WAIT(); __syncthreads();
#pragma unroll
            for (int pp = 0; pp < 2; ++pp) { const int p = (2 * vcu + pp) & 511, b = p >> 6, g = p & 63; bf16* dst = UH + (size_t)(g * 2048 + b * 256) * 384 + 256;
                for (int idx = tid; idx < 256 * 16; idx += 512) { const int c = idx >> 4, pc = idx & 15; *(GAS v4u*)(dst + (size_t)c * 384 + pc * 8) = *(const LAS v4u*)(EL + (pp * 256 + c) * 128 + pc * 8); } }
            LDS_WAIT(); __syncthreads();
        }
        for (int rep_ = 0; rep_ <= ((PROBE_REP_MASK >> 3) & 1); ++rep_)
        { const int u = vcu & 255, bh = u >> 3, seg = u & 7, b = bh >> 2, h = bh & 3, mf = b * SEQ + seg * 512;
            for (int i = tid; i < 64 * gla::PP / 2; i += 512) ((LAS unsigned*)(lds + gla::O_P))[i] = 0u;
            f32x16 S[4];
            gla::meta_state(lds, KM, VM, AL, w_gate_up, b_gate, h, S, tid, wave, lane);
            for (int j = 0; j < seg; ++j) {
                const float* ds = DS + (size_t)(bh * 7 + j) * (16 * 2048); const float* dd = DD + (bh * 7 + j) * 128;
#pragma unroll
                for (int kt = 0; kt < 4; ++kt)
#pragma unroll
                    for (int g4 = 0; g4 < 4; ++g4) { const f32x4 a = *(const GAS f32x4*)(ds + ((kt * 4 + g4) * 512 + tid) * 4), d4 = *(const GAS f32x4*)(dd + 32 * kt + 8 * g4 + 4 * (lane >> 5));
#pragma unroll
                        for (int e = 0; e < 4; ++e) S[kt][4 * g4 + e] = __expf(d4[e]) * S[kt][4 * g4 + e] + a[e]; }
            }
            float dsum = 0.f; gla::Pref pf;
            gla::prefetch<true>(pf, Qb, Kb, LAb, Vb, mf, h, tid);
            for (int c = 0; c < 8; ++c)
                gla::chunk<true>(lds, Qb, Kb, LAb, Vb, SR, gla_norm_g, OG, mf + 64 * c, c < 7 ? mf + 64 * (c + 1) : -1, h, S, pf, dsum, tid, wave, lane);
            __syncthreads();
        }
    }
    SEAM(3);

    if (IN(4)) for (int rep_ = 0; rep_ <= ((PROBE_REP_MASK >> 4) & 1); ++rep_) {
        { pg8::Gemm g{UH, TZ, 384, 384, 384, 256}; pg8::GroupOrder S{G, bx}; pg8::EpiS E{GS};
          pg8::gemm_phase<pg8::EpiS, pg8::GroupOrder, true>(lds, g, S, E, wave); }
        { pg8::Gemm g{OG, WT_o, D, D, D, 256}; pg8::StaticOrder S; S.init(M, D, G, bx); pg8::EpiYG E{SZG, YG};
          pg8::gemm_phase<pg8::EpiYG, pg8::StaticOrder, true>(lds, g, S, E, wave); }
    }
    SEAM(4);

    if (IN(5)) for (int rep_ = 0; rep_ <= ((PROBE_REP_MASK >> 5) & 1); ++rep_) {
        pg8::Gemm g{GS, WT_glu, D, D, D, 256}; pg8::StaticOrder S; S.init(M, 2 * D, G, bx); pg8::EpiGlu E{YG, SZS, MIX, b_glu};
        pg8::gemm_phase<pg8::EpiGlu, pg8::StaticOrder, true>(lds, g, S, E, wave);
    }
    SEAM(5);

    if (IN(6)) for (int rep_ = 0; rep_ <= ((PROBE_REP_MASK >> 6) & 1); ++rep_) {
        pg8::Gemm g{MIX, WT_out, D, D, D, 256}; pg8::StaticOrder S; S.init(M, D, G, bx); pg8::EpiF32 E{T1, D};
        pg8::gemm_phase<pg8::EpiF32, pg8::StaticOrder, true>(lds, g, S, E, wave);
    }
    SEAM(6);

    if (IN(7)) for (int rep_ = 0; rep_ <= ((PROBE_REP_MASK >> 7) & 1); ++rep_) {
        PHASE_IDS();
        for (int m = gw; m < M; m += NGW) {
            const GAS f32x4* tr = (const GAS f32x4*)(T1 + (size_t)m * D) + lane; const GAS f32x4* xr = (const GAS f32x4*)(x_in + (size_t)m * D) + lane;
            const GAS f32x4* g1 = (const GAS f32x4*)g_mix_post + lane; const GAS f32x4* g2 = (const GAS f32x4*)g_ffn_pre + lane;
            f32x4 v[4]; float s = 0.f;
#pragma unroll
            for (int j = 0; j < 4; ++j) { v[j] = tr[64 * j]; s += (v[j].x * v[j].x + v[j].y * v[j].y) + (v[j].z * v[j].z + v[j].w * v[j].w); }
            const float rs = 1.0f / sqrtf(wave_sum(s) * (1.f / 1024.f) + EPS); float s2 = 0.f;
#pragma unroll
            for (int j = 0; j < 4; ++j) { const f32x4 g = g1[64 * j], xv = xr[64 * j]; v[j] = (f32x4){xv.x + v[j].x * rs * g.x, xv.y + v[j].y * rs * g.y, xv.z + v[j].z * rs * g.z, xv.w + v[j].w * rs * g.w};
                s2 += (v[j].x * v[j].x + v[j].y * v[j].y) + (v[j].z * v[j].z + v[j].w * v[j].w);
                *((GAS f32x4*)(out + (size_t)m * D) + lane + 64 * j) = v[j]; }
            const float rs2 = 1.0f / sqrtf(wave_sum(s2) * (1.f / 1024.f) + EPS);
            GAS unsigned long long* o8 = (GAS unsigned long long*)(HN + (size_t)m * D) + lane;
#pragma unroll
            for (int j = 0; j < 4; ++j) { const f32x4 g = g2[64 * j];
                o8[64 * j] = (unsigned long long)pk2(v[j].x * rs2 * g.x, v[j].y * rs2 * g.y) | ((unsigned long long)pk2(v[j].z * rs2 * g.z, v[j].w * rs2 * g.w) << 32); }
        }
    }
    SEAM(7);

    if (IN(8)) for (int rep_ = 0; rep_ <= ((PROBE_REP_MASK >> 8) & 1); ++rep_) {
        pg8::Gemm g{HN, WT_ff1, D, D, D, 256}; pg8::StaticOrder S; S.init(M, FF, G, bx); pg8::EpiRelu2 E{F1, FF};
        pg8::gemm_phase<pg8::EpiRelu2, pg8::StaticOrder, true>(lds, g, S, E, wave);
    }
    SEAM(8);

    if (IN(9)) for (int rep_ = 0; rep_ <= ((PROBE_REP_MASK >> 9) & 1); ++rep_) {
        pg8::Gemm g{F1, WT_ff2, FF, FF, FF, 256}; pg8::StaticOrder S; S.init(M, D, G, bx); pg8::EpiF32 E{T2, D};
        pg8::gemm_phase<pg8::EpiF32, pg8::StaticOrder, true>(lds, g, S, E, wave);
    }
    SEAM(9);

    if (IN(10)) {
        PHASE_IDS();
        for (int m = gw; m < M; m += NGW) {
            const GAS f32x4* tr = (const GAS f32x4*)(T2 + (size_t)m * D) + lane; GAS f32x4* orow = (GAS f32x4*)(out + (size_t)m * D) + lane;
            const GAS f32x4* g1 = (const GAS f32x4*)g_ffn_post + lane;
            f32x4 v[4]; float s = 0.f;
#pragma unroll
            for (int j = 0; j < 4; ++j) { v[j] = tr[64 * j]; s += (v[j].x * v[j].x + v[j].y * v[j].y) + (v[j].z * v[j].z + v[j].w * v[j].w); }
            const float rs = 1.0f / sqrtf(wave_sum(s) * (1.f / 1024.f) + EPS);
#pragma unroll
            for (int j = 0; j < 4; ++j) { const f32x4 g = g1[64 * j], hv = orow[64 * j];
                orow[64 * j] = (f32x4){hv.x + v[j].x * rs * g.x, hv.y + v[j].y * rs * g.y, hv.z + v[j].z * rs * g.z, hv.w + v[j].w * rs * g.w}; }
        }
    }
#undef IN
#undef SEAM
#undef x_in
#undef meta_tokens
#undef g_mix_pre
#undef w_in
#undef w_gate_up
#undef b_gate
#undef gla_norm_g
#undef w_o_gla
#undef a_re
#undef a_im
#undef log_step
#undef b_re
#undef b_im
#undef c_re
#undef c_im
#undef d_skip
#undef w_glu
#undef b_glu
#undef w_out
#undef g_mix_post
#undef g_ffn_pre
#undef w_ff1
#undef w_ff2
#undef g_ffn_post
}

extern "C" void kernel_launch(void* const* d_in, const int* in_sizes, int n_in, void* d_out, int out_size, void* d_ws, size_t ws_size, hipStream_t stream) {
    static int grid = 0;
    if (grid == 0) {
        if (n_in != 24 || in_sizes[0] != M * D || out_size != M * D || ws_size < WS_END) { fprintf(stderr, "kernel_launch: unexpected shapes (n_in %d, in0 %d, out %d, ws %zu)\n", n_in, n_in > 0 ? in_sizes[0] : -1, out_size, ws_size); grid = -1; return; }
        int dev = 0, cus = 0;
        if (hipGetDevice(&dev) != hipSuccess || hipDeviceGetAttribute(&cus, hipDeviceAttributeMultiprocessorCount, dev) != hipSuccess) { grid = -1; return; }
        if (hipFuncSetAttribute((const void*)fwd_kernel, hipFuncAttributeMaxDynamicSharedMemorySize, LDS_BYTES) != hipSuccess) { fprintf(stderr, "kernel_launch: hipFuncSetAttribute failed\n"); grid = -1; return; }
        int per_cu = 0;
        if (hipOccupancyMaxActiveBlocksPerMultiprocessor(&per_cu, (const void*)fwd_kernel, NWAVES * 64, LDS_BYTES) != hipSuccess || per_cu < 1) fprintf(stderr, "kernel_launch: occupancy query says %d\n", per_cu);
        (void)hipGetLastError();
        if (cus < 256) { fprintf(stderr, "kernel_launch: this kernel needs 256 CUs (one resident workgroup each), device has %d\n", cus); grid = -1; return; }
        grid = 256;
    }
    if (grid < 0) return;
    if (hipMemsetAsync((char*)d_ws + WS_CTL, 0, CTL_ZERO_BYTES, stream) != hipSuccess) return;
    Args a{};
    for (int i = 0; i < 24; ++i) a.in[i] = (const float*)d_in[i];
    a.out = (float*)d_out; a.ws = (unsigned char*)d_ws;
    if (N_LAUNCHES == 1) {
        a.ph_lo = 0; a.ph_hi = N_PHASES; a.li = 0;
        hipLaunchKernelGGL(fwd_kernel, dim3(grid), dim3(NWAVES * 64), LDS_BYTES, stream, a);
    } else {
        for (int li = 0; li < N_PHASES; ++li) { a.ph_lo = li; a.ph_hi = li + 1; a.li = li;
            hipLaunchKernelGGL(fwd_kernel, dim3(grid), dim3(NWAVES * 64), LDS_BYTES, stream, a); }
    }
}
```

Measured before the change: 1.687 ms.

## Split GLA prefetch, hoist SSM meta-state, restructure phase-0 prep work

The GLA chunk prefetch is split into separate log-alpha, V and K/Q loads, each issued as soon as its LDS staging is consumed, and the SR gate load is hoisted ahead of the output computation. The SSM meta-token state dot product moves from phase 3 into idle waves of phase 2 and is stored in a new HM scratch buffer. Phase 0 weight transposes and SSM parameter setup are reorganized with vectorized loads, a larger LDS scratch stride and more unrolling. The meta-state KS·vm loop is vectorized to f32x4 LDS reads, and new probe-repeat masks are added. This trades more registers (larger Pref) for earlier memory issue and better overlap.

```diff
diff --git a/kernel.hip b/kernel.hip
--- a/kernel.hip
+++ b/kernel.hip
@@ -310,7 +310,8 @@
 constexpr size_t SM_AL = SM_VM + 16 * 1024 * 4;
 constexpr size_t SM_UM = SM_AL + 16 * 16 * 4;
 constexpr size_t SM_L16 = SM_UM + 16 * 1024 * 4;
-constexpr size_t SM_END = SM_L16 + 64 * 64 * 2 * 4;
+constexpr size_t SM_HM = SM_L16 + 64 * 64 * 2 * 4;
+constexpr size_t SM_END = SM_HM + 64 * 128 * 4;
 static_assert(SM_END <= MiB, "small region");
 constexpr int CW_BAR = 4096;
 
@@ -404,7 +405,7 @@
 
 __device__ __forceinline__ void p0_transpose_item(const float* W, int ldw, int src_col0, int K, bf16* WT, int dst_row0, LAS float* scr, int kb, int lane) {
     const int k0 = 64 * kb;
-#pragma unroll 8
+#pragma unroll 16
     for (int i = 0; i < 32; ++i) { const int kk = 2 * i + (lane >> 5); scr[kk * 33 + (lane & 31)] = W[(size_t)(k0 + kk) * ldw + src_col0 + (lane & 31)]; }
     LDS_WAIT(); asm volatile("" ::: "memory");
     const int c = lane & 7;
@@ -437,18 +438,25 @@
 __device__ __forceinline__ s16x4 tr4(const LAS unsigned char* p) { return __builtin_bit_cast(s16x4, __builtin_amdgcn_ds_read_tr16_b64_v4i16((LAS v4i16_t*)p)); }
 __device__ __forceinline__ bf16x8 cat8(s16x4 a, s16x4 b) { return __builtin_shufflevector(a, b, 0, 1, 2, 3, 4, 5, 6, 7); }
 
-struct Pref { unsigned la[8]; v4u k[2], q[2], v[4]; };
+struct Pref { unsigned la[16]; v4u k[2], q[2], v[4]; };
+__device__ __forceinline__ void prefetch_la(Pref& pf, const bf16* __restrict__ LAg, int m0, int h, int tid) {
+    const bf16* lp = LAg + (size_t)(m0 + 16 * (tid >> 7)) * GKEY + h * DKH + (tid & 127);
+#pragma unroll
+    for (int i = 0; i < 16; ++i) pf.la[i] = (unsigned)lp[(size_t)i * GKEY];
+}
+__device__ __forceinline__ void prefetch_v(Pref& pf, const bf16* __restrict__ Vg, int m0, int h, int tid) {
+#pragma unroll
+    for (int j = 0; j < 4; ++j) pf.v[j] = *(const GAS v4u*)(Vg + (size_t)(m0 + (tid >> 5) + 16 * j) * GVAL + h * DVH + (tid & 31) * 8);
+}
+template <bool WANT_O>
+__device__ __forceinline__ void prefetch_kq(Pref& pf, const bf16* __restrict__ Qg, const bf16* __restrict__ Kg, int m0, int h, int tid) {
+#pragma unroll
+    for (int i = 0; i < 2; ++i) { const size_t o = (size_t)(m0 + (tid >> 4) + 32 * i) * GKEY + h * DKH + (tid & 15) * 8;
+        pf.k[i] = *(const GAS v4u*)(Kg + o); if (WANT_O) pf.q[i] = *(const GAS v4u*)(Qg + o); }
+}
 template <bool WANT_O>
 __device__ __forceinline__ void prefetch(Pref& pf, const bf16* __restrict__ Qg, const bf16* __restrict__ Kg, const bf16* __restrict__ LAg, const bf16* __restrict__ Vg, int m0, int h, int tid) {
-    const int kc = tid & 127, tq = tid >> 7;
-    const bf16* lp = LAg + (size_t)(m0 + 16 * tq) * GKEY + h * DKH + kc;
-#pragma unroll
-    for (int i = 0; i < 8; ++i) pf.la[i] = (unsigned)lp[(size_t)(2 * i) * GKEY] | ((unsigned)lp[(size_t)(2 * i + 1) * GKEY] << 16);
-#pragma unroll
-    for (int i = 0; i < 2; ++i) { const size_t o = (size_t)(m0 + (tid >> 4) + 32 * i) * GKEY + h * DKH + (tid & 15) * 8;
-        pf.k[i] = *(const GAS v4u*)(Kg + o); if (WANT_O) pf.q[i] = *(const GAS v4u*)(Qg + o); }
-#pragma unroll
-    for (int j = 0; j < 4; ++j) pf.v[j] = *(const GAS v4u*)(Vg + (size_t)(m0 + (tid >> 5) + 16 * j) * GVAL + h * DVH + (tid & 31) * 8);
+    prefetch_la(pf, LAg, m0, h, tid); prefetch_v(pf, Vg, m0, h, tid); prefetch_kq<WANT_O>(pf, Qg, Kg, m0, h, tid);
 }
 
 template <bool WANT_O>
@@ -462,8 +470,9 @@
     float c16[16];
     { float run = 0.f;
 #pragma unroll
-      for (int i = 0; i < 8; ++i) { run += pg8::bflo(pf.la[i]); c16[2 * i] = run; run += pg8::bfhi(pf.la[i]); c16[2 * i + 1] = run; }
+      for (int i = 0; i < 16; ++i) { run += pg8::bflo(pf.la[i]); c16[i] = run; }
       TOT[tq * 128 + kc] = run; }
+    if (m0n >= 0) prefetch_la(pf, LAg, m0n, h, tid);
     LDS_WAIT(); __builtin_amdgcn_s_barrier(); asm volatile("" ::: "memory");
     { const float t0 = TOT[kc], t1 = TOT[128 + kc], t2 = TOT[256 + kc], t3 = TOT[384 + kc];
       const float off = tq == 0 ? 0.f : (tq == 1 ? t0 : (tq == 2 ? t0 + t1 : t0 + t1 + t2));
@@ -472,6 +481,7 @@
       for (int i = 0; i < 16; ++i) Bm[(16 * tq + i) * 128 + kc] = off + c16[i]; }
 #pragma unroll
     for (int j = 0; j < 4; ++j) *(LAS v4u*)(Vs + ((tid >> 5) + 16 * j) * VP + (tid & 31) * 8) = pf.v[j];
+    if (m0n >= 0) prefetch_v(pf, Vg, m0n, h, tid);
     LDS_WAIT(); __builtin_amdgcn_s_barrier(); asm volatile("" ::: "memory");
     { const int kblk = (tid & 15) * 8, b16 = kblk & ~15, p0 = b16 + ((kblk & 8) ? 4 : 0), p1 = b16 + ((kblk & 8) ? 12 : 8);
 #pragma unroll
@@ -497,10 +507,16 @@
       if (tid < 16) { const f32x4 l0 = *(const LAS f32x4*)(Bm + 63 * 128 + 8 * tid), l1 = *(const LAS f32x4*)(Bm + 63 * 128 + 8 * tid + 4);
         *(LAS f32x4*)(DKs + 8 * tid) = (f32x4){__expf(l0[0]), __expf(l0[1]), __expf(l0[2]), __expf(l0[3])};
         *(LAS f32x4*)(DKs + 8 * tid + 4) = (f32x4){__expf(l1[0]), __expf(l1[1]), __expf(l1[2]), __expf(l1[3])}; } }
-    if (m0n >= 0) prefetch<WANT_O>(pf, Qg, Kg, LAg, Vg, m0n, h, tid);
+    if (m0n >= 0) prefetch_kq<WANT_O>(pf, Qg, Kg, m0n, h, tid);
     LDS_WAIT(); __builtin_amdgcn_s_barrier(); asm volatile("" ::: "memory");
     const int fr = lane & 15, fq = lane >> 4, r = lane & 31, hh = lane >> 5, v0 = 32 * wid;
     const int trq = (lane & 15) >> 2, trp = lane & 3, blk = (lane >> 4) & 1;
+    v4u sw[4];
+    const size_t gbase = (size_t)(m0 + (tid >> 3)) * GVAL + h * DVH + (tid & 7) * 8;
+    if (WANT_O) {
+#pragma unroll
+        for (int j = 0; j < 4; ++j) sw[j] = *(const GAS v4u*)(SRg + gbase + 64 * j);
+    }
     if (WANT_O) {
 #pragma unroll
         for (int rep = 0; rep < 2; ++rep) {
@@ -571,10 +587,9 @@
             for (int j = 0; j < 16; ++j) OT[(32 * tt + (j & 3) + 8 * (j >> 2) + 4 * hh) * OP + v0 + r] = (bf16)f2bf(o[tt][j]);
         LDS_WAIT(); __builtin_amdgcn_s_barrier(); asm volatile("" ::: "memory");
         const int t = tid >> 3, part = tid & 7;
-        v4u ow[4], sw[4]; float q = 0.f;
-        const size_t gbase = (size_t)(m0 + t) * GVAL + h * DVH + part * 8;
-#pragma unroll
-        for (int j = 0; j < 4; ++j) { sw[j] = *(const GAS v4u*)(SRg + gbase + 64 * j); ow[j] = *(const LAS v4u*)(OT + t * OP + part * 8 + 64 * j); }
+        v4u ow[4]; float q = 0.f;
+#pragma unroll
+        for (int j = 0; j < 4; ++j) ow[j] = *(const LAS v4u*)(OT + t * OP + part * 8 + 64 * j);
 #pragma unroll
         for (int j = 0; j < 4; ++j) { const float a0 = pg8::bflo(ow[j].x), a1 = pg8::bfhi(ow[j].x), a2 = pg8::bflo(ow[j].y), a3 = pg8::bfhi(ow[j].y), a4 = pg8::bflo(ow[j].z), a5 = pg8::bfhi(ow[j].z), a6 = pg8::bflo(ow[j].w), a7 = pg8::bfhi(ow[j].w);
             q += (a0 * a0 + a1 * a1) + (a2 * a2 + a3 * a3) + (a4 * a4 + a5 * a5) + (a6 * a6 + a7 * a7); }
@@ -611,10 +626,11 @@
 #pragma unroll
     for (int kt = 0; kt < 4; ++kt)
 #pragma unroll
-        for (int j = 0; j < 16; ++j) { const int k = 32 * kt + (j & 3) + 8 * (j >> 2) + 4 * hh; float a = 0.f;
-#pragma unroll
-            for (int s = 0; s < 16; ++s) a += KS[s * 128 + k] * vm[s];
-            S[kt][j] = a; }
+        for (int g4 = 0; g4 < 4; ++g4) { f32x4 a = (f32x4){0.f, 0.f, 0.f, 0.f};
+#pragma unroll
+            for (int s = 0; s < 16; ++s) a += *(const LAS f32x4*)(KS + s * 128 + 32 * kt + 8 * g4 + 4 * hh) * vm[s];
+#pragma unroll
+            for (int e = 0; e < 4; ++e) S[kt][4 * g4 + e] = a[e]; }
     LDS_WAIT(); __syncthreads();
 }
 }
@@ -665,6 +681,7 @@
     bf16* SZG = (bf16*)out; bf16* SZS = (bf16*)out + (size_t)M * D;
     float* KM = (float*)(ws + WS_SMALL + SM_KM); float* VM = (float*)(ws + WS_SMALL + SM_VM); float* AL = (float*)(ws + WS_SMALL + SM_AL);
     float* UM = (float*)(ws + WS_SMALL + SM_UM); float* L16 = (float*)(ws + WS_SMALL + SM_L16);
+    float* HM = (float*)(ws + WS_SMALL + SM_HM);
     float* DS = (float*)(ws + WS_DS); float* DD = (float*)(ws + WS_DS + 32 * MiB);
 
     for (int u = wave * 64 + LANE_ID(); u < (LDS_BYTES - LDSCTL_OFF) / 4; u += NWAVES * 64) ((LAS unsigned*)(lds + LDSCTL_OFF))[u] = 0u;
@@ -678,11 +695,12 @@
     if (IN(0)) for (int rep_ = 0; rep_ <= ((PROBE_REP_MASK >> 0) & 1); ++rep_) {
         PHASE_IDS();
         if (vcu < 41) {
+            const float* meta_p = meta_tokens; const float* gpre_p = g_mix_pre; const float* w_in_p = w_in;
             LAS float* XNM = (LAS float*)lds;
             LAS float* PART = (LAS float*)(lds + 65536);
 #pragma unroll
             for (int rr = 0; rr < 2; ++rr) { const int row = 2 * wave + rr;
-                const GAS f32x4* xr = (const GAS f32x4*)(meta_tokens + (size_t)row * D) + lane; const GAS f32x4* gr = (const GAS f32x4*)g_mix_pre + lane;
+                const GAS f32x4* xr = (const GAS f32x4*)(meta_p + (size_t)row * D) + lane; const GAS f32x4* gr = (const GAS f32x4*)gpre_p + lane;
                 f32x4 v[4]; float s = 0.f;
 #pragma unroll
                 for (int j = 0; j < 4; ++j) { v[j] = xr[64 * j]; s += (v[j].x * v[j].x + v[j].y * v[j].y) + (v[j].z * v[j].z + v[j].w * v[j].w); }
@@ -702,7 +720,7 @@
             for (int k4 = 0; k4 < 32; ++k4) { const int k = 128 * wave + 4 * k4;
                 float wv[4];
 #pragma unroll
-                for (int e = 0; e < 4; ++e) wv[e] = colok ? w_in[(size_t)(k + e) * IN_W + src + lane] : 0.f;
+                for (int e = 0; e < 4; ++e) wv[e] = colok ? w_in_p[(size_t)(k + e) * IN_W + src + lane] : 0.f;
 #pragma unroll
                 for (int rr = 0; rr < 16; ++rr) { const f32x4 xv = *(const LAS f32x4*)(XNM + rr * 1024 + k); acc[rr] += (xv.x * wv[0] + xv.y * wv[1]) + (xv.z * wv[2] + xv.w * wv[3]); } }
 #pragma unroll
@@ -715,72 +733,110 @@
                 if (col < ncol) dst[rr * dld + dcol + col] = s; }
             LDS_WAIT(); __syncthreads();
         }
-        LAS float* scr = (LAS float*)(lds + wave * 16384);
+        LAS float* scr = (LAS float*)(lds + wave * 17408);
         constexpr int I_IN = 192 * 16, I_O = 32 * 16, I_GLU = 64 * 16, I_OUT = 32 * 16, I_FF1 = 128 * 16, I_FF2 = 32 * 64;
-        constexpr int I_WA = 8 * 128, I_SSM = 64 * 16, I_XN = M;
-        constexpr int NITEMS = I_IN + I_O + I_GLU + I_OUT + I_FF1 + I_FF2 + I_WA + I_SSM + I_XN;
-        for (int it = gw; it < NITEMS; it += NGW) {
-            int r = it;
-            if (r < I_IN) { const int rb = r >> 4, kb = r & 15, d0 = 32 * rb; p0_transpose_item(w_in, IN_W, d0 < 3072 ? d0 : d0 + 16, D, WT_in, d0, scr, kb, lane); continue; } r -= I_IN;
-            if (r < I_O) { const int rb = r >> 4, kb = r & 15; p0_transpose_item(w_o_gla, D, 32 * rb, GVAL, WT_o, 32 * rb, scr, kb, lane); continue; } r -= I_O;
-            if (r < I_GLU) { const int rb = r >> 4, kb = r & 15, d0 = 32 * rb, pn = d0 >> 8, wi = d0 & 255;
-                p0_transpose_item(w_glu, 2 * D, wi < 128 ? 128 * pn + wi : 1024 + 128 * pn + (wi - 128), D, WT_glu, d0, scr, kb, lane); continue; } r -= I_GLU;
-            if (r < I_OUT) { const int rb = r >> 4, kb = r & 15; p0_transpose_item(w_out, D, 32 * rb, D, WT_out, 32 * rb, scr, kb, lane); continue; } r -= I_OUT;
-            if (r < I_FF1) { const int rb = r >> 4, kb = r & 15; p0_transpose_item(w_ff1, FF, 32 * rb, D, WT_ff1, 32 * rb, scr, kb, lane); continue; } r -= I_FF1;
-            if (r < I_FF2) { const int rb = r >> 6, kb = r & 63; p0_transpose_item(w_ff2, D, 32 * rb, FF, WT_ff2, 32 * rb, scr, kb, lane); continue; } r -= I_FF2;
-            if (r < I_WA) {
-                const int nb = r >> 7, kb = r & 127, n = 64 * nb + lane;
-                float wg[16];
-#pragma unroll
-                for (int rr = 0; rr < 16; ++rr) wg[rr] = w_gate_up[rr * GKEY + n];
-                float o8[8];
-#pragma unroll
-                for (int e = 0; e < 8; ++e) { const float* wr_ = w_in + (size_t)(8 * kb + e) * IN_W + SRC_A; float s = 0.f;
-#pragma unroll
-                    for (int rr = 0; rr < 16; ++rr) s += wr_[rr] * wg[rr];
-                    o8[e] = s; }
-                *(GAS v4u*)(WT_in + (size_t)(6144 + n) * D + 8 * kb) = (v4u){pk2(o8[0], o8[1]), pk2(o8[2], o8[3]), pk2(o8[4], o8[5]), pk2(o8[6], o8[7])};
-                continue; } r -= I_WA;
-            if (r < I_SSM) {
-                const int g = r >> 4, d = r & 15, n = lane;
-                LAS float* BBr = scr;
-                LAS float* BBi = scr + 1024;
-                LAS float* LDr = scr + 2048;
-                LAS float* LDi = scr + 2112;
-                const float ar = a_re[g * SN + n], ai = a_im[g * SN + n], dt = expf(log_step[g]);
-                const float mag = expf(ar * dt), lr = mag * cosf(ai * dt), li = mag * sinf(ai * dt);
-                const float zr = lr - 1.0f, zi = li, den = ar * ar + ai * ai, fre = (zr * ar + zi * ai) / den, fim = (zi * ar - zr * ai) / den;
-                float bbr[16], bbi[16];
-#pragma unroll
-                for (int j = 0; j < 16; ++j) { const float br = b_re[(g * SN + n) * SHG + j], bi = b_im[(g * SN + n) * SHG + j];
-                    bbr[j] = fre * br - fim * bi; bbi[j] = fre * bi + fim * br; BBr[n * 16 + j] = bbr[j]; BBi[n * 16 + j] = bbi[j]; }
-                auto powl = [&](int p) { const float mg = expf((float)p * (ar * dt)), an = (float)p * (ai * dt); return cpx{mg * cosf(an), mg * sinf(an)}; };
-                const cpx wd = powl(d), wd1 = powl(d + 1), w15 = powl(15 - d);
-                LDr[n] = wd.r; LDi[n] = wd.i;
-                LDS_WAIT(); asm volatile("" ::: "memory");
-                {
-                    const int i = lane >> 2, j0 = (lane & 3) * 4; float a4[4] = {0.f, 0.f, 0.f, 0.f};
-                    for (int nn = 0; nn < SN; ++nn) { const cpx c = cpx{c_re[(g * SHG + i) * SN + nn], c_im[(g * SHG + i) * SN + nn]}; const cpx cw = cmul(c, cpx{LDr[nn], LDi[nn]});
-#pragma unroll
-                        for (int e = 0; e < 4; ++e) a4[e] += cw.r * BBr[nn * 16 + j0 + e] - cw.i * BBi[nn * 16 + j0 + e]; }
-                    if (d == 0) {
-#pragma unroll
-                        for (int e = 0; e < 4; ++e) if (i == j0 + e) a4[e] += d_skip[g * SHG + i]; }
-                    const v2u val = (v2u){pk2(a4[0], a4[1]), pk2(a4[2], a4[3])}, zero = (v2u){0u, 0u};
-                    for (int t = d; t < 16; ++t) *(GAS v2u*)(TZ + (size_t)(g * 256 + 16 * t + i) * 384 + 16 * (t - d) + j0) = val;
-                    if (d >= 1) for (int t = 0; t + d < 16; ++t) *(GAS v2u*)(TZ + (size_t)(g * 256 + 16 * t + i) * 384 + 16 * (t + d) + j0) = zero;
-                }
-                for (int i = 0; i < 16; ++i) { const cpx c = cpx{c_re[(g * SHG + i) * SN + n], c_im[(g * SHG + i) * SN + n]}; const cpx cl = cmul(c, wd1);
-                    TZ[(size_t)(g * 256 + 16 * d + i) * 384 + 256 + n] = (bf16)f2bf(cl.r); TZ[(size_t)(g * 256 + 16 * d + i) * 384 + 320 + n] = (bf16)f2bf(-cl.i); }
-                { unsigned pr[8], pi[8];
-#pragma unroll
-                    for (int j = 0; j < 16; j += 2) { const cpx v0 = cmul(w15, cpx{bbr[j], bbi[j]}), v1 = cmul(w15, cpx{bbr[j + 1], bbi[j + 1]}); pr[j >> 1] = pk2(v0.r, v1.r); pi[j >> 1] = pk2(v0.i, v1.i); }
-                    GAS v4u* p0 = (GAS v4u*)(MS + (size_t)(g * 128 + n) * 256 + 16 * d); p0[0] = (v4u){pr[0], pr[1], pr[2], pr[3]}; p0[1] = (v4u){pr[4], pr[5], pr[6], pr[7]};
-                    GAS v4u* p1 = (GAS v4u*)(MS + (size_t)(g * 128 + 64 + n) * 256 + 16 * d); p1[0] = (v4u){pi[0], pi[1], pi[2], pi[3]}; p1[1] = (v4u){pi[4], pi[5], pi[6], pi[7]}; }
-                if (d == 0) { const cpx w16 = powl(16); L16[(g * SN + n) * 2] = w16.r; L16[(g * SN + n) * 2 + 1] = w16.i; }
-                LDS_WAIT(); asm volatile("" ::: "memory");
-                continue; } r -= I_SSM;
-            rms_row_to_bf16(x_in + (size_t)r * D, g_mix_pre, XN + (size_t)r * D, lane);
+        constexpr int I_WA = 8 * 128, I_SSM = 64 * 16, I_T = I_IN + I_O + I_GLU + I_OUT + I_FF1 + I_FF2;
+        if (gw < I_SSM) {
+            const float* a_re_p = a_re; const float* a_im_p = a_im; const float* ls_p = log_step; const float* b_re_p = b_re; const float* b_im_p = b_im;
+            const float* c_re_p = c_re; const float* c_im_p = c_im; const float* dsk_p = d_skip;
+            const int g = gw >> 4, d = gw & 15, n = lane;
+            LAS float* BBr = scr;
+            LAS float* BBi = scr + 1024;
+            LAS float* CWr = scr + 2048;
+            LAS float* CWi = scr + 2048 + 1040;
+            const float ar = a_re_p[g * SN + n], ai = a_im_p[g * SN + n], dt = expf(ls_p[g]);
+            const float mag = expf(ar * dt), lr = mag * cosf(ai * dt), li = mag * sinf(ai * dt);
+            const float zr = lr - 1.0f, zi = li, den = ar * ar + ai * ai, fre = (zr * ar + zi * ai) / den, fim = (zi * ar - zr * ai) / den;
+            float bbr[16], bbi[16];
+            { f32x4 br4[4], bi4[4];
+#pragma unroll
+              for (int q = 0; q < 4; ++q) { br4[q] = *(const GAS f32x4*)(b_re_p + (g * SN + n) * SHG + 4 * q); bi4[q] = *(const GAS f32x4*)(b_im_p + (g * SN + n) * SHG + 4 * q); }
+#pragma unroll
+              for (int j = 0; j < 16; ++j) { const float br = br4[j >> 2][j & 3], bi = bi4[j >> 2][j & 3];
+                bbr[j] = fre * br - fim * bi; bbi[j] = fre * bi + fim * br; BBr[n * 16 + j] = bbr[j]; BBi[n * 16 + j] = bbi[j]; } }
+            auto powl = [&](int pw) { const float mg = expf((float)pw * (ar * dt)), an = (float)pw * (ai * dt); return cpx{mg * cosf(an), mg * sinf(an)}; };
+            const cpx wd = powl(d), wd1 = powl(d + 1), w15 = powl(15 - d);
+            float cr16[16], ci16[16];
+#pragma unroll
+            for (int i = 0; i < 16; ++i) { cr16[i] = c_re_p[(g * SHG + i) * SN + n]; ci16[i] = c_im_p[(g * SHG + i) * SN + n]; }
+#pragma unroll
+            for (int i = 0; i < 16; ++i) { const cpx cw = cmul(cpx{cr16[i], ci16[i]}, wd); CWr[i * 65 + n] = cw.r; CWi[i * 65 + n] = cw.i; }
+            LDS_WAIT(); asm volatile("" ::: "memory");
+            {
+                const int i = lane >> 2, j0 = (lane & 3) * 4; float a4[4] = {0.f, 0.f, 0.f, 0.f};
+#pragma unroll 8
+                for (int nn = 0; nn < SN; ++nn) { const float cwr = CWr[i * 65 + nn], cwi = CWi[i * 65 + nn];
+                    const f32x4 br = *(const LAS f32x4*)(BBr + nn * 16 + j0), bi = *(const LAS f32x4*)(BBi + nn * 16 + j0);
+#pragma unroll
+                    for (int e = 0; e < 4; ++e) a4[e] += cwr * br[e] - cwi * bi[e]; }
+                if (d == 0) {
+#pragma unroll
+                    for (int e = 0; e < 4; ++e) if (i == j0 + e) a4[e] += dsk_p[g * SHG + i]; }
+                const v2u val = (v2u){pk2(a4[0], a4[1]), pk2(a4[2], a4[3])}, zero = (v2u){0u, 0u};
+                for (int t = d; t < 16; ++t) *(GAS v2u*)(TZ + (size_t)(g * 256 + 16 * t + i) * 384 + 16 * (t - d) + j0) = val;
+                if (d >= 1) for (int t = 0; t + d < 16; ++t) *(GAS v2u*)(TZ + (size_t)(g * 256 + 16 * t + i) * 384 + 16 * (t + d) + j0) = zero;
+            }
+#pragma unroll
+            for (int i = 0; i < 16; ++i) { const cpx cl = cmul(cpx{cr16[i], ci16[i]}, wd1);
+                TZ[(size_t)(g * 256 + 16 * d + i) * 384 + 256 + n] = (bf16)f2bf(cl.r); TZ[(size_t)(g * 256 + 16 * d + i) * 384 + 320 + n] = (bf16)f2bf(-cl.i); }
+            { unsigned pr[8], pi[8];
+#pragma unroll
+                for (int j = 0; j < 16; j += 2) { const cpx v0 = cmul(w15, cpx{bbr[j], bbi[j]}), v1 = cmul(w15, cpx{bbr[j + 1], bbi[j + 1]}); pr[j >> 1] = pk2(v0.r, v1.r); pi[j >> 1] = pk2(v0.i, v1.i); }
+                GAS v4u* p0 = (GAS v4u*)(MS + (size_t)(g * 128 + n) * 256 + 16 * d); p0[0] = (v4u){pr[0], pr[1], pr[2], pr[3]}; p0[1] = (v4u){pr[4], pr[5], pr[6], pr[7]};
+                GAS v4u* p1 = (GAS v4u*)(MS + (size_t)(g * 128 + 64 + n) * 256 + 16 * d); p1[0] = (v4u){pi[0], pi[1], pi[2], pi[3]}; p1[1] = (v4u){pi[4], pi[5], pi[6], pi[7]}; }
+            if (d == 0) { const cpx w16 = powl(16); L16[(g * SN + n) * 2] = w16.r; L16[(g * SN + n) * 2 + 1] = w16.i; }
+            LDS_WAIT(); asm volatile("" ::: "memory");
+        }
+        if (gw >= NGW - I_WA) {
+            const float* w_in_p = w_in; const float* wgu_p = w_gate_up;
+            const int r = gw - (NGW - I_WA), nb = r >> 7, kb = r & 127, n = 64 * nb + lane;
+            float wg[16];
+#pragma unroll
+            for (int rr = 0; rr < 16; ++rr) wg[rr] = wgu_p[rr * GKEY + n];
+            float o8[8];
+#pragma unroll
+            for (int e = 0; e < 8; ++e) { const float* wr_ = w_in_p + (size_t)(8 * kb + e) * IN_W + SRC_A; float sacc = 0.f;
+#pragma unroll
+                for (int rr = 0; rr < 16; ++rr) sacc += wr_[rr] * wg[rr];
+                o8[e] = sacc; }
+            *(GAS v4u*)(WT_in + (size_t)(6144 + n) * D + 8 * kb) = (v4u){pk2(o8[0], o8[1]), pk2(o8[2], o8[3]), pk2(o8[4], o8[5]), pk2(o8[6], o8[7])};
+        }
+        {
+            const float* w_in_p = w_in; const float* w_o_p = w_o_gla; const float* w_glu_p = w_glu; const float* w_out_p = w_out; const float* w_ff1_p = w_ff1; const float* w_ff2_p = w_ff2;
+            for (int it = gw; it < I_T; it += NGW) {
+                int r = it;
+                if (r < I_IN) { const int rb = r >> 4, kb = r & 15, d0 = 32 * rb; p0_transpose_item(w_in_p, IN_W, d0 < 3072 ? d0 : d0 + 16, D, WT_in, d0, scr, kb, lane); continue; } r -= I_IN;
+                if (r < I_O) { const int rb = r >> 4, kb = r & 15; p0_transpose_item(w_o_p, D, 32 * rb, GVAL, WT_o, 32 * rb, scr, kb, lane); continue; } r -= I_O;
+                if (r < I_GLU) { const int rb = r >> 4, kb = r & 15, d0 = 32 * rb, pn = d0 >> 8, wi = d0 & 255;
+                    p0_transpose_item(w_glu_p, 2 * D, wi < 128 ? 128 * pn + wi : 1024 + 128 * pn + (wi - 128), D, WT_glu, d0, scr, kb, lane); continue; } r -= I_GLU;
+                if (r < I_OUT) { const int rb = r >> 4, kb = r & 15; p0_transpose_item(w_out_p, D, 32 * rb, D, WT_out, 32 * rb, scr, kb, lane); continue; } r -= I_OUT;
+                if (r < I_FF1) { const int rb = r >> 4, kb = r & 15; p0_transpose_item(w_ff1_p, FF, 32 * rb, D, WT_ff1, 32 * rb, scr, kb, lane); continue; } r -= I_FF1;
+                { const int rb = r >> 6, kb = r & 63; p0_transpose_item(w_ff2_p, D, 32 * rb, FF, WT_ff2, 32 * rb, scr, kb, lane); }
+            }
+        }
+        {
+            const float* xp = x_in; const float* gp = g_mix_pre;
+            const GAS f32x4* gr = (const GAS f32x4*)gp + lane;
+            f32x4 gv[4];
+#pragma unroll
+            for (int j = 0; j < 4; ++j) gv[j] = gr[64 * j];
+            const int gw2 = (vcu - 41) * NWAVES + wave, NGW2 = (G - 41) * NWAVES;
+            if (vcu >= 41)
+            for (int m = gw2; m < M; m += 2 * NGW2) {
+                const int m2 = (m + NGW2 < M) ? m + NGW2 : m;
+                const GAS f32x4* xa = (const GAS f32x4*)(xp + (size_t)m * D) + lane; const GAS f32x4* xb = (const GAS f32x4*)(xp + (size_t)m2 * D) + lane;
+                f32x4 va[4], vb[4]; float sa = 0.f, sb = 0.f;
+#pragma unroll
+                for (int j = 0; j < 4; ++j) { va[j] = xa[64 * j]; vb[j] = xb[64 * j]; }
+#pragma unroll
+                for (int j = 0; j < 4; ++j) { sa += (va[j].x * va[j].x + va[j].y * va[j].y) + (va[j].z * va[j].z + va[j].w * va[j].w); sb += (vb[j].x * vb[j].x + vb[j].y * vb[j].y) + (vb[j].z * vb[j].z + vb[j].w * vb[j].w); }
+                const float ra = 1.0f / sqrtf(wave_sum(sa) * (1.f / 1024.f) + EPS), rb = 1.0f / sqrtf(wave_sum(sb) * (1.f / 1024.f) + EPS);
+                GAS unsigned long long* oa = (GAS unsigned long long*)(XN + (size_t)m * D) + lane; GAS unsigned long long* ob = (GAS unsigned long long*)(XN + (size_t)m2 * D) + lane;
+#pragma unroll
+                for (int j = 0; j < 4; ++j) {
+                    oa[64 * j] = (unsigned long long)pk2(va[j].x * ra * gv[j].x, va[j].y * ra * gv[j].y) | ((unsigned long long)pk2(va[j].z * ra * gv[j].z, va[j].w * ra * gv[j].w) << 32);
+                    ob[64 * j] = (unsigned long long)pk2(vb[j].x * rb * gv[j].x, vb[j].y * rb * gv[j].y) | ((unsigned long long)pk2(vb[j].z * rb * gv[j].z, vb[j].w * rb * gv[j].w) << 32); }
+            }
         }
     }
     SEAM(0);
@@ -792,12 +848,14 @@
     }
     SEAM(1);
 
-    if (IN(2)) for (int rep_ = 0; rep_ <= ((PROBE_REP_MASK >> 2) & 1); ++rep_) {
+    if (IN(2)) {
+        for (int rep_ = 0; rep_ <= ((PROBE_REP_MASK >> 2) & 1); ++rep_)
         { pg8::Gemm g{UH, MS, 384, 256, 256, 128}; pg8::GroupOrder S{G, bx};
           pg8::EpiE E{UH};
           pg8::gemm_phase<pg8::EpiE, pg8::GroupOrder, true>(lds, g, S, E, wave); }
-        PHASE_IDS();
-        { const int u = vcu & 255, bh = u >> 3, seg = u & 7;
+        for (int rep_ = 0; rep_ <= ((PROBE_REP_MASK >> 11) & 1); ++rep_)
+        { PHASE_IDS();
+          const int u = vcu & 255, bh = u >> 3, seg = u & 7;
             if (seg < 7) {
                 const int b = bh >> 2, h = bh & 3, mf = b * SEQ + seg * 512;
                 f32x16 S[4];
@@ -815,6 +873,15 @@
 #pragma unroll
                     for (int g4 = 0; g4 < 4; ++g4) *(GAS f32x4*)(ds + ((kt * 4 + g4) * 512 + tid) * 4) = (f32x4){S[kt][4 * g4], S[kt][4 * g4 + 1], S[kt][4 * g4 + 2], S[kt][4 * g4 + 3]};
                 if (tid < 128) DD[(bh * 7 + seg) * 128 + tid] = dsum;
+            } else if (wave < 2) {
+                const int g = 2 * bh + wave, n = lane; float hr = 0.f, hi_ = 0.f;
+                const bf16* m0p = MS + (size_t)(g * 128 + n) * 256; const bf16* m1p = MS + (size_t)(g * 128 + 64 + n) * 256;
+                for (int kb = 0; kb < 32; ++kb) { const v4u a = *(const GAS v4u*)(m0p + 8 * kb), c4 = *(const GAS v4u*)(m1p + 8 * kb);
+                    const float* up = UM + (kb >> 1) * D + g * SHG + (kb & 1) * 8;
+                    const f32x4 u0 = *(const GAS f32x4*)up, u1 = *(const GAS f32x4*)(up + 4);
+                    hr += (pg8::bflo(a.x) * u0[0] + pg8::bfhi(a.x) * u0[1]) + (pg8::bflo(a.y) * u0[2] + pg8::bfhi(a.y) * u0[3]) + (pg8::bflo(a.z) * u1[0] + pg8::bfhi(a.z) * u1[1]) + (pg8::bflo(a.w) * u1[2] + pg8::bfhi(a.w) * u1[3]);
+                    hi_ += (pg8::bflo(c4.x) * u0[0] + pg8::bfhi(c4.x) * u0[1]) + (pg8::bflo(c4.y) * u0[2] + pg8::bfhi(c4.y) * u0[3]) + (pg8::bflo(c4.z) * u1[0] + pg8::bfhi(c4.z) * u1[1]) + (pg8::bflo(c4.w) * u1[2] + pg8::bfhi(c4.w) * u1[3]); }
+                HM[g * 128 + n] = hr; HM[g * 128 + 64 + n] = hi_;
             }
         }
         __syncthreads();
@@ -822,24 +889,21 @@
     SEAM(2);
 
     if (IN(3)) {
-        PHASE_IDS();
+        for (int rep_ = 0; rep_ <= ((PROBE_REP_MASK >> 10) & 1); ++rep_)
         {
+            PHASE_IDS();
             LAS bf16* EL = (LAS bf16*)lds;
 #pragma unroll
             for (int pp = 0; pp < 2; ++pp) { const int p = (2 * vcu + pp) & 511, b = p >> 6, g = p & 63; const bf16* src = UH + (size_t)(g * 2048 + b * 256) * 384 + 256;
-                for (int idx = tid; idx < 256 * 16; idx += 512) { const int c = idx >> 4, pc = idx & 15; *(LAS v4u*)(EL + (pp * 256 + c) * 128 + pc * 8) = *(const GAS v4u*)(src + (size_t)c * 384 + pc * 8); } }
+                v4u tmp[8];
+#pragma unroll
+                for (int it = 0; it < 8; ++it) { const int idx = tid + 512 * it, c = idx >> 4, pc = idx & 15; tmp[it] = *(const GAS v4u*)(src + (size_t)c * 384 + pc * 8); }
+#pragma unroll
+                for (int it = 0; it < 8; ++it) { const int idx = tid + 512 * it, c = idx >> 4, pc = idx & 15; *(LAS v4u*)(EL + (pp * 256 + c) * 128 + pc * 8) = tmp[it]; } }
             LDS_WAIT(); __syncthreads();
             if (wave < 2) {
                 const int p = (2 * vcu + wave) & 511, g = p & 63, n = lane;
-                float hr = 0.f, hi_ = 0.f;
-                {
-                    const bf16* m0p = MS + (size_t)(g * 128 + n) * 256; const bf16* m1p = MS + (size_t)(g * 128 + 64 + n) * 256;
-                    for (int kb = 0; kb < 32; ++kb) { const v4u a = *(const GAS v4u*)(m0p + 8 * kb), c4 = *(const GAS v4u*)(m1p + 8 * kb);
-                        const float* up = UM + (kb >> 1) * D + g * SHG + (kb & 1) * 8;
-                        const f32x4 u0 = *(const GAS f32x4*)up, u1 = *(const GAS f32x4*)(up + 4);
-                        hr += (pg8::bflo(a.x) * u0[0] + pg8::bfhi(a.x) * u0[1]) + (pg8::bflo(a.y) * u0[2] + pg8::bfhi(a.y) * u0[3]) + (pg8::bflo(a.z) * u1[0] + pg8::bfhi(a.z) * u1[1]) + (pg8::bflo(a.w) * u1[2] + pg8::bfhi(a.w) * u1[3]);
-                        hi_ += (pg8::bflo(c4.x) * u0[0] + pg8::bfhi(c4.x) * u0[1]) + (pg8::bflo(c4.y) * u0[2] + pg8::bfhi(c4.y) * u0[3]) + (pg8::bflo(c4.z) * u1[0] + pg8::bfhi(c4.z) * u1[1]) + (pg8::bflo(c4.w) * u1[2] + pg8::bfhi(c4.w) * u1[3]); }
-                }
+                float hr = HM[g * 128 + n], hi_ = HM[g * 128 + 64 + n];
                 const float lr = L16[(g * SN + n) * 2], li = L16[(g * SN + n) * 2 + 1];
                 LAS bf16* el = EL + wave * 256 * 128 + n;
 #pragma unroll 8
@@ -848,13 +912,15 @@
                     const float nr = lr * hr - li * hi_ + er, ni = lr * hi_ + li * hr + ei; hr = nr; hi_ = ni; }
             }
             LDS_WAIT(); __syncthreads();
+            if (rep_ == ((PROBE_REP_MASK >> 10) & 1))
 #pragma unroll
             for (int pp = 0; pp < 2; ++pp) { const int p = (2 * vcu + pp) & 511, b = p >> 6, g = p & 63; bf16* dst = UH + (size_t)(g * 2048 + b * 256) * 384 + 256;
                 for (int idx = tid; idx < 256 * 16; idx += 512) { const int c = idx >> 4, pc = idx & 15; *(GAS v4u*)(dst + (size_t)c * 384 + pc * 8) = *(const LAS v4u*)(EL + (pp * 256 + c) * 128 + pc * 8); } }
             LDS_WAIT(); __syncthreads();
         }
         for (int rep_ = 0; rep_ <= ((PROBE_REP_MASK >> 3) & 1); ++rep_)
-        { const int u = vcu & 255, bh = u >> 3, seg = u & 7, b = bh >> 2, h = bh & 3, mf = b * SEQ + seg * 512;
+        { PHASE_IDS();
+          const int u = vcu & 255, bh = u >> 3, seg = u & 7, b = bh >> 2, h = bh & 3, mf = b * SEQ + seg * 512;
             for (int i = tid; i < 64 * gla::PP / 2; i += 512) ((LAS unsigned*)(lds + gla::O_P))[i] = 0u;
             f32x16 S[4];
             gla::meta_state(lds, KM, VM, AL, w_gate_up, b_gate, h, S, tid, wave, lane);
@@ -867,10 +933,10 @@
 #pragma unroll
                         for (int e = 0; e < 4; ++e) S[kt][4 * g4 + e] = __expf(d4[e]) * S[kt][4 * g4 + e] + a[e]; }
             }
-            float dsum = 0.f; gla::Pref pf;
+            float dsum = 0.f; gla::Pref pf; const float* gn_p = gla_norm_g;
             gla::prefetch<true>(pf, Qb, Kb, LAb, Vb, mf, h, tid);
             for (int c = 0; c < 8; ++c)
-                gla::chunk<true>(lds, Qb, Kb, LAb, Vb, SR, gla_norm_g, OG, mf + 64 * c, c < 7 ? mf + 64 * (c + 1) : -1, h, S, pf, dsum, tid, wave, lane);
+                gla::chunk<true>(lds, Qb, Kb, LAb, Vb, SR, gn_p, OG, mf + 64 * c, c < 7 ? mf + 64 * (c + 1) : -1, h, S, pf, dsum, tid, wave, lane);
             __syncthreads();
         }
     }
@@ -898,9 +964,10 @@
 
     if (IN(7)) for (int rep_ = 0; rep_ <= ((PROBE_REP_MASK >> 7) & 1); ++rep_) {
         PHASE_IDS();
+        const float* xp = x_in; const float* gpost_p = g_mix_post; const float* gfpre_p = g_ffn_pre;
         for (int m = gw; m < M; m += NGW) {
-            const GAS f32x4* tr = (const GAS f32x4*)(T1 + (size_t)m * D) + lane; const GAS f32x4* xr = (const GAS f32x4*)(x_in + (size_t)m * D) + lane;
-            const GAS f32x4* g1 = (const GAS f32x4*)g_mix_post + lane; const GAS f32x4* g2 = (const GAS f32x4*)g_ffn_pre + lane;
+            const GAS f32x4* tr = (const GAS f32x4*)(T1 + (size_t)m * D) + lane; const GAS f32x4* xr = (const GAS f32x4*)(xp + (size_t)m * D) + lane;
+            const GAS f32x4* g1 = (const GAS f32x4*)gpost_p + lane; const GAS f32x4* g2 = (const GAS f32x4*)gfpre_p + lane;
             f32x4 v[4]; float s = 0.f;
 #pragma unroll
             for (int j = 0; j < 4; ++j) { v[j] = tr[64 * j]; s += (v[j].x * v[j].x + v[j].y * v[j].y) + (v[j].z * v[j].z + v[j].w * v[j].w); }
@@ -932,9 +999,10 @@
 
     if (IN(10)) {
         PHASE_IDS();
+        const float* gfpost_p = g_ffn_post;
         for (int m = gw; m < M; m += NGW) {
             const GAS f32x4* tr = (const GAS f32x4*)(T2 + (size_t)m * D) + lane; GAS f32x4* orow = (GAS f32x4*)(out + (size_t)m * D) + lane;
-            const GAS f32x4* g1 = (const GAS f32x4*)g_ffn_post + lane;
+            const GAS f32x4* g1 = (const GAS f32x4*)gfpost_p + lane;
             f32x4 v[4]; float s = 0.f;
 #pragma unroll
             for (int j = 0; j < 4; ++j) { v[j] = tr[64 * j]; s += (v[j].x * v[j].x + v[j].y * v[j].y) + (v[j].z * v[j].z + v[j].w * v[j].w); }
```

New measurement: 1.639 ms. 1.03x faster.
